# Optimization experiments

Measured on AMD Instinct MI355X. Metric: run time of the kernel, lower is better.

## Reference

```python
"""One inference step of a hybrid diffusion / flow-matching backbone (DEPTH layers, shared weights).

Layer (for both context and latent tokens; modulation vector = c for latents, c_ctx for context):
  x += 1/2 * g1 * SwiGLU1(adaLN(RMSNorm(x)))                       (macaron half-step FFN)
  x += g2 * W_out [ attn | hgrn2 | conv ](adaLN(RMSNorm(x)) @ W_in)  (parallel head groups)
  x += 1/2 * g3 * SwiGLU2(adaLN(RMSNorm(x)))                       (macaron half-step FFN)
Head groups of the D_MODEL mixing width: windowed GQA with sink logits + QK-norm (D/2),
bidirectional HGRN2 chunkwise recurrence (D/4), Conformer convolution module (D/4).
Context tokens read only context tokens; latent tokens read their window plus all context keys
(attention) and start each directional scan from the cached final context state.

Inputs:
  x_prompt  (BATCH, SEQ, D_MODEL)          context tokens of new requests (group i)
  x_sample  (DEC_BATCH, DEC_SEQ, D_MODEL)  noisy latent tokens on a GRID_W-wide grid (group ii)
  cache_k   (DEC_BATCH, DEPTH, N_KV_HEADS, PAST_LEN, HEAD_DIM)  QK-normed context keys
  cache_v   (DEC_BATCH, DEPTH, N_KV_HEADS, PAST_LEN, HEAD_DIM)  context values
  state_rec (DEC_BATCH, DEPTH, 2, N_REC_HEADS, REC_DK, REC_DV)  final context HGRN2 states [fwd, bwd]
  c         (DEC_BATCH, D_MODEL)           conditioning vectors of the latent requests
  then weights (stacked over DEPTH).
Output tuple:
  (y_prompt  (BATCH, SEQ, D_MODEL),
   y_sample  (DEC_BATCH, DEC_SEQ, D_MODEL),
   new_cache_k   (BATCH, DEPTH, N_KV_HEADS, SEQ, HEAD_DIM),
   new_cache_v   (BATCH, DEPTH, N_KV_HEADS, SEQ, HEAD_DIM),
   new_state_rec (BATCH, DEPTH, 2, N_REC_HEADS, REC_DK, REC_DV))
"""
import jax, jax.numpy as jnp
from jax import lax
import numpy as np

D_MODEL = 2048
BATCH = 32
SEQ = 256
DEPTH = 2
DEC_BATCH = 2
DEC_SEQ = 4096
PAST_LEN = 512

GRID_W = 64
HEAD_DIM = 128
D_ATTN = D_MODEL // 2
N_Q_HEADS = D_ATTN // HEAD_DIM
N_KV_HEADS = max(1, N_Q_HEADS // 4)
Q_PER_KV = N_Q_HEADS // N_KV_HEADS
WINDOW = 128
ATTN_BLOCK = 128
ATTN_SCALE = HEAD_DIM ** -0.5
ROPE_BASE = 10000.0
MASK_VALUE = -1e30
D_REC = D_MODEL // 4
REC_DK = 128
REC_DV = 128
N_REC_HEADS = D_REC // REC_DV
D_REC_K = N_REC_HEADS * REC_DK
REC_CHUNK = 32
CONV_CH = D_MODEL // 4
CONV_WIDTH = 31
D_MIX = D_ATTN + D_REC + CONV_CH
D_FF = 256 * ((8 * D_MODEL // 3 + 255) // 256)
N_MOD = 9
EPS = 1e-6
GATE_FLOOR = 1e-30
IN_SIZES = (D_ATTN, N_KV_HEADS * HEAD_DIM, N_KV_HEADS * HEAD_DIM, D_REC_K, D_REC_K, D_REC_K, D_REC, D_REC, CONV_CH, CONV_CH)
IN_COLS = sum(IN_SIZES)
IN_SPLITS = tuple(int(s) for s in np.cumsum(IN_SIZES)[:-1])


F32 = jnp.float32


def rms_norm(x, g):
    xf = x.astype(F32)
    y = xf * lax.rsqrt(jnp.mean(xf * xf, axis=-1, keepdims=True) + EPS)
    return (y * g.astype(F32)).astype(x.dtype)


def layer_norm(x, g, b):
    xf = x.astype(F32)
    mu = jnp.mean(xf, axis=-1, keepdims=True)
    var = jnp.mean(jnp.square(xf - mu), axis=-1, keepdims=True)
    y = (xf - mu) * lax.rsqrt(var + EPS)
    return (y * g.astype(F32) + b.astype(F32)).astype(x.dtype)


def swiglu(h, w_in, w_out):
    a, b = jnp.split(h @ w_in, 2, axis=-1)
    return (jax.nn.silu(a) * b) @ w_out


def axial_rope(x):
    n = x.shape[-2]
    rows = n // GRID_W
    row = jnp.repeat(jnp.arange(rows), GRID_W)
    col = jnp.arange(rows * GRID_W) % GRID_W
    quarter = HEAD_DIM // 4
    half = HEAD_DIM // 2
    inv_freq = ROPE_BASE ** (-jnp.arange(quarter, dtype=F32) / quarter)
    xf = x.astype(F32)

    def rotate(xh, pos):
        ang = pos.astype(F32)[:, None] * inv_freq
        cos, sin = jnp.cos(ang), jnp.sin(ang)
        x1, x2 = xh[..., :quarter], xh[..., quarter:]
        return jnp.concatenate([x1 * cos - x2 * sin, x1 * sin + x2 * cos], axis=-1)

    out = jnp.concatenate([rotate(xf[..., :half], row), rotate(xf[..., half:], col)], axis=-1)
    return out.astype(x.dtype)


def sink_attend(s, v, sink):
    sk = sink.astype(F32)[None, :, :, None, None]
    m = jnp.maximum(jnp.max(s, axis=-1, keepdims=True), sk)
    p = jnp.exp(s - m)
    den = jnp.sum(p, axis=-1, keepdims=True) + jnp.exp(sk - m)
    return jnp.einsum('bkgqs,bksd->bkgqd', p, v) / den


def context_attention(q, k, v, sink):
    B, KV, G, T, HD = q.shape
    nb = T // ATTN_BLOCK
    kf, vf = k.astype(F32), v.astype(F32)
    qb = q.astype(F32).reshape(B, KV, G, nb, ATTN_BLOCK, HD).transpose(3, 0, 1, 2, 4, 5)

    def block(qi):
        s = jnp.einsum('bkgqd,bksd->bkgqs', qi, kf) * ATTN_SCALE
        return sink_attend(s, vf, sink)

    o = lax.map(block, qb)
    return o.transpose(1, 2, 3, 0, 4, 5).reshape(B, KV, G, T, HD)


def latent_attention(q, k, v, k_ctx, v_ctx, sink):
    B, KV, G, N, HD = q.shape
    nb = N // ATTN_BLOCK
    span = 3 * ATTN_BLOCK
    pad = ((0, 0), (0, 0), (ATTN_BLOCK, ATTN_BLOCK), (0, 0))
    kp = jnp.pad(k.astype(F32), pad)
    vp = jnp.pad(v.astype(F32), pad)
    kc, vc = k_ctx.astype(F32), v_ctx.astype(F32)
    qb = q.astype(F32).reshape(B, KV, G, nb, ATTN_BLOCK, HD).transpose(3, 0, 1, 2, 4, 5)

    def block(args):
        i, qi = args
        start = i * ATTN_BLOCK
        ki = lax.dynamic_slice_in_dim(kp, start, span, axis=2)
        vi = lax.dynamic_slice_in_dim(vp, start, span, axis=2)
        qpos = start + jnp.arange(ATTN_BLOCK)
        kpos = start - ATTN_BLOCK + jnp.arange(span)
        valid = (jnp.abs(qpos[:, None] - kpos[None, :]) <= WINDOW) & (kpos >= 0) & (kpos < N)
        s_loc = jnp.where(valid, jnp.einsum('bkgqd,bksd->bkgqs', qi, ki) * ATTN_SCALE, MASK_VALUE)
        s_ctx = jnp.einsum('bkgqd,bksd->bkgqs', qi, kc) * ATTN_SCALE
        return sink_attend(jnp.concatenate([s_loc, s_ctx], axis=-1), jnp.concatenate([vi, vc], axis=2), sink)

    o = lax.map(block, (jnp.arange(nb), qb))
    return o.transpose(1, 2, 3, 0, 4, 5).reshape(B, KV, G, N, HD)


def forget_gate(z, lb):
    z = z.astype(F32)
    lb = lb.astype(F32)
    f = lb + (1.0 - lb) * jax.nn.sigmoid(z)
    log_f = jnp.log(jnp.maximum(f, GATE_FLOOR))
    k = (1.0 - lb) * jax.nn.sigmoid(-z)
    return k, log_f


def hgrn_scan(q, k, v, log_f, s0):
    B, H, T, DK = q.shape
    nc = T // REC_CHUNK
    causal = jnp.tril(jnp.ones((REC_CHUNK, REC_CHUNK), dtype=bool))[:, :, None]

    def to_chunks(a):
        return a.reshape(B, H, nc, REC_CHUNK, a.shape[-1]).transpose(2, 0, 1, 3, 4)

    def step(S, inp):
        qc, kc, vc, lc = inp
        cum = jnp.cumsum(lc, axis=-2)
        o_inter = jnp.einsum('bhtd,bhde->bhte', qc * jnp.exp(cum), S)
        diff = cum[:, :, :, None, :] - cum[:, :, None, :, :]
        decay = jnp.where(causal, jnp.exp(jnp.where(causal, diff, 0.0)), 0.0)
        a = jnp.einsum('bhtd,bhsd,bhtsd->bhts', qc, kc, decay)
        o = o_inter + jnp.einsum('bhts,bhse->bhte', a, vc)
        last = cum[:, :, -1:, :]
        S_new = jnp.exp(last[:, :, 0, :])[..., None] * S + jnp.einsum('bhsd,bhse->bhde', kc * jnp.exp(last - cum), vc)
        return S_new, o

    S, o = lax.scan(step, s0, (to_chunks(q), to_chunks(k), to_chunks(v), to_chunks(log_f)))
    return o.transpose(1, 2, 0, 3, 4).reshape(B, H, T, v.shape[-1]), S


def rec_bidir(q, k_f, k_b, lf_f, lf_b, v, s0_f, s0_b):
    o_f, s_f = hgrn_scan(q, k_f, v, lf_f, s0_f)
    rev = lambda a: jnp.flip(a, axis=2)
    o_b, s_b = hgrn_scan(rev(q), rev(k_b), rev(v), rev(lf_b), s0_b)
    return o_f + rev(o_b), s_f, s_b


def conv_module(a, b, w, bias, ln_g, ln_b):
    h = a * jax.nn.sigmoid(b)
    half = CONV_WIDTH // 2
    h = lax.conv_general_dilated(h, w[:, None, :].astype(h.dtype), window_strides=(1,), padding=[(half, half)],
                                 dimension_numbers=('NWC', 'WIO', 'NWC'), feature_group_count=CONV_CH)
    h = layer_norm(h + bias, ln_g, ln_b)
    return jax.nn.silu(h)


def mixer(h, P, l, lb_l, ctx):
    B, T, _ = h.shape
    dt = h.dtype
    zq, zk, zv, rq, rf_f, rf_b, ri, rg, ca, cb = jnp.split(h @ P['w_in'][l], IN_SPLITS, axis=-1)
    q = rms_norm(zq.reshape(B, T, N_KV_HEADS, Q_PER_KV, HEAD_DIM), P['q_norm_g'][l]).transpose(0, 2, 3, 1, 4)
    k = rms_norm(zk.reshape(B, T, N_KV_HEADS, HEAD_DIM), P['k_norm_g'][l]).transpose(0, 2, 1, 3)
    v = zv.reshape(B, T, N_KV_HEADS, HEAD_DIM).transpose(0, 2, 1, 3)
    sink = P['attn_sink'][l].reshape(N_KV_HEADS, Q_PER_KV)
    heads = lambda a, d: a.reshape(B, T, N_REC_HEADS, d).transpose(0, 2, 1, 3).astype(F32)
    lb = lb_l.reshape(2, N_REC_HEADS, 1, REC_DK)
    qr = heads(rq, REC_DK)
    vr = heads(ri, REC_DV)
    kf, lf_f = forget_gate(heads(rf_f, REC_DK), lb[0])
    kb, lf_b = forget_gate(heads(rf_b, REC_DK), lb[1])
    if ctx is None:
        attn = context_attention(q, k, v, sink)
        zero = jnp.zeros((B, N_REC_HEADS, REC_DK, REC_DV), F32)
        rec, s_f, s_b = rec_bidir(qr, kf, kb, lf_f, lf_b, vr, zero, zero)
        new_ctx = (k, v, jnp.stack([s_f, s_b], axis=1).astype(dt))
    else:
        k_ctx, v_ctx, s_ctx = ctx
        attn = latent_attention(axial_rope(q), axial_rope(k), v, k_ctx, v_ctx, sink)
        rec, _, _ = rec_bidir(qr, kf, kb, lf_f, lf_b, vr, s_ctx[:, 0].astype(F32), s_ctx[:, 1].astype(F32))
        new_ctx = None
    attn = attn.transpose(0, 3, 1, 2, 4).reshape(B, T, D_ATTN).astype(dt)
    rec = rms_norm(rec.transpose(0, 2, 1, 3), P['rec_norm_g'][l]).reshape(B, T, D_REC).astype(dt) * jax.nn.silu(rg)
    conv = conv_module(ca, cb, P['conv_w'][l], P['conv_b'][l], P['conv_ln_g'][l], P['conv_ln_b'][l])
    out = jnp.concatenate([attn, rec, conv], axis=-1) @ P['w_out'][l]
    return out, new_ctx


def trunk_layer(x, cond, P, l, lb_l, ctx):
    mod = (jax.nn.silu(cond) @ P['w_ada'][l] + P['b_ada'][l])[:, None, :]
    sh1, sc1, g1, sh2, sc2, g2, sh3, sc3, g3 = jnp.split(mod, N_MOD, axis=-1)
    h = rms_norm(x, P['norm_g'][l, 0]) * (1 + sc1) + sh1
    x = x + 0.5 * g1 * swiglu(h, P['w_ffn_in'][l, 0], P['w_ffn_out'][l, 0])
    h = rms_norm(x, P['norm_g'][l, 1]) * (1 + sc2) + sh2
    mix, new_ctx = mixer(h, P, l, lb_l, ctx)
    x = x + g2 * mix
    h = rms_norm(x, P['norm_g'][l, 2]) * (1 + sc3) + sh3
    x = x + 0.5 * g3 * swiglu(h, P['w_ffn_in'][l, 1], P['w_ffn_out'][l, 1])
    return x, new_ctx


def setup_inputs(seed: int = 0) -> dict:
    key = jax.random.key(seed)
    ks = jax.random.split(key, 24)
    nrm = lambda k, shape, s: jax.random.normal(k, shape, F32) * s
    return {
        'x_prompt': nrm(ks[0], (BATCH, SEQ, D_MODEL), 1.0),
        'x_sample': nrm(ks[1], (DEC_BATCH, DEC_SEQ, D_MODEL), 1.0),
        'cache_k': nrm(ks[2], (DEC_BATCH, DEPTH, N_KV_HEADS, PAST_LEN, HEAD_DIM), 1.0),
        'cache_v': nrm(ks[3], (DEC_BATCH, DEPTH, N_KV_HEADS, PAST_LEN, HEAD_DIM), 1.0),
        'state_rec': nrm(ks[4], (DEC_BATCH, DEPTH, 2, N_REC_HEADS, REC_DK, REC_DV), 0.5),
        'c': nrm(ks[5], (DEC_BATCH, D_MODEL), 1.0),
        'c_ctx': nrm(ks[6], (D_MODEL,), 1.0),
        'w_ada': nrm(ks[7], (DEPTH, D_MODEL, N_MOD * D_MODEL), 0.5 * D_MODEL ** -0.5),
        'b_ada': nrm(ks[8], (DEPTH, N_MOD * D_MODEL), 0.02),
        'norm_g': 1.0 + nrm(ks[9], (DEPTH, 3, D_MODEL), 0.05),
        'w_ffn_in': nrm(ks[10], (DEPTH, 2, D_MODEL, 2 * D_FF), D_MODEL ** -0.5),
        'w_ffn_out': nrm(ks[11], (DEPTH, 2, D_FF, D_MODEL), D_FF ** -0.5),
        'w_in': nrm(ks[12], (DEPTH, D_MODEL, IN_COLS), D_MODEL ** -0.5),
        'w_out': nrm(ks[13], (DEPTH, D_MIX, D_MODEL), D_MIX ** -0.5),
        'q_norm_g': 1.0 + nrm(ks[14], (DEPTH, HEAD_DIM), 0.05),
        'k_norm_g': 1.0 + nrm(ks[15], (DEPTH, HEAD_DIM), 0.05),
        'attn_sink': nrm(ks[16], (DEPTH, N_Q_HEADS), 0.5),
        'rec_lb_logits': nrm(ks[17], (DEPTH, 2, D_REC_K), 0.5),
        'rec_norm_g': 1.0 + nrm(ks[18], (DEPTH, N_REC_HEADS, REC_DV), 0.05),
        'conv_w': nrm(ks[19], (DEPTH, CONV_WIDTH, CONV_CH), CONV_WIDTH ** -0.5),
        'conv_b': nrm(ks[20], (DEPTH, CONV_CH), 0.02),
        'conv_ln_g': 1.0 + nrm(ks[21], (DEPTH, CONV_CH), 0.05),
        'conv_ln_b': nrm(ks[22], (DEPTH, CONV_CH), 0.02),
    }


def reference(x_prompt, x_sample, cache_k, cache_v, state_rec, c, c_ctx, w_ada, b_ada, norm_g, w_ffn_in, w_ffn_out,
              w_in, w_out, q_norm_g, k_norm_g, attn_sink, rec_lb_logits, rec_norm_g, conv_w, conv_b, conv_ln_g, conv_ln_b):
    P = {'w_ada': w_ada, 'b_ada': b_ada, 'norm_g': norm_g, 'w_ffn_in': w_ffn_in, 'w_ffn_out': w_ffn_out,
         'w_in': w_in, 'w_out': w_out, 'q_norm_g': q_norm_g, 'k_norm_g': k_norm_g, 'attn_sink': attn_sink,
         'rec_norm_g': rec_norm_g, 'conv_w': conv_w, 'conv_b': conv_b, 'conv_ln_g': conv_ln_g, 'conv_ln_b': conv_ln_b}
    p_lb = jax.nn.softmax(rec_lb_logits.astype(F32), axis=0)
    lb_all = jnp.cumsum(p_lb, axis=0) - p_lb[:1]

    h = x_prompt
    ks, vs, ss = [], [], []
    for l in range(DEPTH):
        h, (k_l, v_l, s_l) = trunk_layer(h, c_ctx[None, :], P, l, lb_all[l], None)
        ks.append(k_l)
        vs.append(v_l)
        ss.append(s_l)
    y_prompt = h
    new_cache_k = jnp.stack(ks, axis=1)
    new_cache_v = jnp.stack(vs, axis=1)
    new_state_rec = jnp.stack(ss, axis=1)

    h = x_sample
    for l in range(DEPTH):
        h, _ = trunk_layer(h, c, P, l, lb_all[l], (cache_k[:, l], cache_v[:, l], state_rec[:, l]))
    y_sample = h
    return (y_prompt, y_sample, new_cache_k, new_cache_v, new_state_rec)
```

## Files before the change

kernel.hip:

```cpp
#include <hip/hip_runtime.h>
#include <cstdio>
#include <cstdint>
#ifndef MK_N_LAUNCHES
#define MK_N_LAUNCHES 1
#endif
namespace pg8 {
#define PG8_LAS __attribute__((address_space(3)))
typedef unsigned short bf16_t;
typedef short bf16x8 __attribute__((ext_vector_type(8)));
typedef float f32x4 __attribute__((ext_vector_type(4)));
typedef unsigned u32x4 __attribute__((ext_vector_type(4)));
constexpr int BM = 256, BK = 64, HALF = 128, HTB = HALF * BK * 2  , STAGE_BYTES = 8 * HTB, NXCD = 8, WGM = 8;

__host__ __device__ __forceinline__ int lds_byte(int r, int c) { const int st = (r >> 4) * 2 + (c >> 5), rr = r & 15, cc = c & 31, ob = rr * 64 + cc * 2; return st * 1024 + (ob ^ (((ob >> 9) & 1) << 5)); }
__host__ __device__ __forceinline__ void stage_rc(int b, int& R, int& C) { const int st = b / 1024, sb = b % 1024, swz = sb ^ (((sb >> 9) & 1) << 5); R = (st >> 1) * 16 + swz / 64; C = (st & 1) * 32 + (swz % 64) / 2; }
__host__ __device__ __forceinline__ int perm32(int rho) { const int n = rho >> 4, i = rho & 15; return 8 * (i >> 2) + 4 * n + (i & 3); }

struct Unit { int pm, pn; };
struct Gemm { const bf16_t* A; const bf16_t* Bt; int M, N, K; };

struct StaticOrder {
    int nM, nN, nwg, G, c;
    __host__ __device__ void init(int M, int N, int G_, int c_) { nM = M / BM; nN = N / BM; nwg = nM * nN; G = G_; c = c_; }
    __host__ __device__ bool next(int i, Unit& u) const {
        const long L = (long)i * G + c; if (L >= nwg) return false;
        int wgid = (int)L; { const int q = nwg / NXCD, r = nwg % NXCD, xcd = wgid % NXCD, off = wgid / NXCD; wgid = (xcd < r ? xcd * (q + 1) : r * (q + 1) + (xcd - r) * q) + off; }
        const int nig = WGM * nN, gid = wgid / nig, fm = gid * WGM, gsz = (nM - fm) < WGM ? (nM - fm) : WGM;
        u.pm = fm + ((wgid % nig) % gsz); u.pn = (wgid % nig) / gsz; return true;
    }
    __device__ __forceinline__ void a_ready(const Unit&) const {}
    __device__ __forceinline__ void done(const Unit&) const {}
};
__device__ __forceinline__ unsigned cvt_pk_bf16(float lo, float hi) { unsigned r; asm volatile("v_cvt_pk_bf16_f32 %0, %1, %2" : "=v"(r) : "v"(lo), "v"(hi)); return r; }
template <class Epi, class Sched, bool ALIGN_EPI = false, bool SP2 = false>
__device__ __forceinline__ void gemm_phase(PG8_LAS unsigned char* lds, const Gemm g, const Sched& S, const Epi& E) {
    int tid_ = threadIdx.x; asm volatile("" : "+v"(tid_)); const int tid = tid_, wid = __builtin_amdgcn_readfirstlane(tid >> 6), lane = tid & 63, wr = wid >> 2, wc = wid & 3, fr = lane & 15, fq = lane >> 4;
    const int K = g.K, nt = K / BK;
    unsigned voffA[2], voffB[2];
#pragma unroll
    for (int i = 0; i < 2; ++i) { int R, C; stage_rc(tid * 16 + i * 8192, R, C); const int Rb = Epi::PERM ? ((R & ~31) + perm32(R & 31)) : R;
        voffA[i] = (unsigned)(R * K + C) * 2u; voffB[i] = (unsigned)(Rb * K + C) * 2u; }
    const size_t kstep = (size_t)(BK * 2);
    const size_t hstep = (size_t)HALF * K * 2;
    const size_t tstep = 2 * hstep;
    const unsigned ldsw = (unsigned)wid * 1024u;
    const int aoff = lds_byte(wr * 64 + fr, fq * 8), boff = lds_byte(wc * 32 + fr, fq * 8);
#define PG8_SA(b, h) (((b) * 2 + (h)) * HTB)
#define PG8_SB(b, h) ((4 + (b) * 2 + (h)) * HTB)
#define PG8_STAGE(bufoff, gbase, voff) do { _Pragma("unroll") for (int _i = 0; _i < 2; ++_i) \
        __builtin_amdgcn_global_load_lds((const unsigned*)((const char*)(gbase) + (voff)[_i]), (PG8_LAS unsigned*)(lds + (bufoff) + ldsw + _i * 8192), 16, 0, 0); } while (0)
#define PG8_LDA(dst, b, h) do { _Pragma("unroll") for (int m = 0; m < 4; ++m) _Pragma("unroll") for (int k = 0; k < 2; ++k) dst[m][k] = *(const PG8_LAS bf16x8*)(lds + PG8_SA(b, h) + aoff + m * 2048 + k * 1024); } while (0)
#define PG8_LDB(dst, b, h) do { _Pragma("unroll") for (int n = 0; n < 2; ++n) _Pragma("unroll") for (int k = 0; k < 2; ++k) dst[n][k] = *(const PG8_LAS bf16x8*)(lds + PG8_SB(b, h) + boff + n * 2048 + k * 1024); } while (0)
#define PG8_MMA(ai, bj, At, Bt) do { __builtin_amdgcn_s_setprio(1); _Pragma("unroll") for (int m = 0; m < 4; ++m) _Pragma("unroll") for (int n = 0; n < 2; ++n) _Pragma("unroll") for (int k = 0; k < 2; ++k) \
        acc[ai][bj][m][n] = __builtin_amdgcn_mfma_f32_16x16x32_bf16(Bt[n][k], At[m][k], acc[ai][bj][m][n], 0, 0, 0); __builtin_amdgcn_s_setprio(0); } while (0)
#define PG8_WAIT_V(n) asm volatile("s_waitcnt vmcnt(" #n ")" ::: "memory")
#define PG8_WAIT_L(n) asm volatile("s_waitcnt lgkmcnt(" #n ")" ::: "memory")
#define PG8_BAR __builtin_amdgcn_s_barrier()
#define PG8_SCHED __builtin_amdgcn_sched_barrier(0)
    Unit cur, nxt; int ui = 0;
    if (!S.next(0, cur)) return;
    f32x4 acc[2][2][4][2];
#pragma unroll
    for (int a = 0; a < 2; ++a)
#pragma unroll
        for (int b = 0; b < 2; ++b)
#pragma unroll
            for (int m = 0; m < 4; ++m)
#pragma unroll
                for (int n = 0; n < 2; ++n) acc[a][b][m][n] = (f32x4){0.f, 0.f, 0.f, 0.f};
    bf16x8 At[4][2], B0[2][2], B1[2][2];
    const char* cA = (const char*)g.A + (size_t)cur.pm * tstep; const char* cB = (const char*)g.Bt + (size_t)cur.pn * tstep;
    S.a_ready(cur);
    if constexpr (SP2) {
        PG8_STAGE(PG8_SB(0, 0), cB, voffB); PG8_STAGE(PG8_SB(0, 1), cB + hstep, voffB); PG8_STAGE(PG8_SA(0, 0), cA, voffA); PG8_STAGE(PG8_SA(0, 1), cA + hstep, voffA);
        if (wr == 1) PG8_BAR;
        PG8_WAIT_V(2); PG8_BAR;
        PG8_STAGE(PG8_SB(1, 0), cB + kstep, voffB); PG8_STAGE(PG8_SA(1, 0), cA + kstep, voffA); PG8_STAGE(PG8_SB(1, 1), cB + hstep + kstep, voffB);
        PG8_WAIT_V(6); PG8_BAR;
    } else {
        PG8_STAGE(PG8_SB(0, 0), cB, voffB); PG8_STAGE(PG8_SA(0, 0), cA, voffA); PG8_STAGE(PG8_SB(0, 1), cB + hstep, voffB); PG8_STAGE(PG8_SA(0, 1), cA + hstep, voffA);
        if (wr == 1) PG8_BAR;
        PG8_WAIT_V(4); PG8_BAR;
        PG8_STAGE(PG8_SB(1, 0), cB + kstep, voffB); PG8_STAGE(PG8_SA(1, 0), cA + kstep, voffA); PG8_STAGE(PG8_SB(1, 1), cB + hstep + kstep, voffB);
        PG8_WAIT_V(6); PG8_BAR;
    }
    for (;;) {
        const bool has_next = S.next(ui + 1, nxt);
        const char* nA = has_next ? (const char*)g.A + (size_t)nxt.pm * tstep : cA; const char* nB = has_next ? (const char*)g.Bt + (size_t)nxt.pn * tstep : cB;
        for (int t = 0; t < nt; t += 2) {
            const bool last = (t == nt - 2);
            const char* a1 = cA + (size_t)(t + 1) * kstep;
            const char* a2 = last ? nA : cA + (size_t)(t + 2) * kstep; const char* b2 = last ? nB : cB + (size_t)(t + 2) * kstep;
            const char* a3 = a2 + kstep; const char* b3 = b2 + kstep;
            if (last && has_next) S.a_ready(nxt);
            if constexpr (SP2) {
            PG8_LDB(B0, 0, 0); PG8_LDB(B1, 0, 1); PG8_SCHED; PG8_LDA(At, 0, 0); PG8_STAGE(PG8_SA(1, 1), a1 + hstep, voffA);
            PG8_WAIT_V(8); PG8_WAIT_L(0); PG8_BAR; PG8_MMA(0, 0, At, B0); PG8_MMA(0, 1, At, B1); PG8_BAR; PG8_SCHED;
            PG8_LDA(At, 0, 1); PG8_STAGE(PG8_SB(0, 0), b2, voffB); PG8_STAGE(PG8_SB(0, 1), b2 + hstep, voffB); PG8_STAGE(PG8_SA(0, 0), a2, voffA);
            PG8_WAIT_V(8); PG8_WAIT_L(0); PG8_BAR; PG8_MMA(1, 0, At, B0); PG8_MMA(1, 1, At, B1); PG8_BAR; PG8_SCHED;
            PG8_LDB(B0, 1, 0); PG8_LDB(B1, 1, 1); PG8_SCHED; PG8_LDA(At, 1, 0); PG8_STAGE(PG8_SA(0, 1), a2 + hstep, voffA);
            PG8_WAIT_V(8); PG8_WAIT_L(0); PG8_BAR; PG8_MMA(0, 0, At, B0); PG8_MMA(0, 1, At, B1); PG8_BAR; PG8_SCHED;
            PG8_LDA(At, 1, 1); PG8_STAGE(PG8_SB(1, 0), b3, voffB); PG8_STAGE(PG8_SB(1, 1), b3 + hstep, voffB); PG8_STAGE(PG8_SA(1, 0), a3, voffA);
            PG8_WAIT_V(8); PG8_WAIT_L(0); PG8_BAR; PG8_MMA(1, 0, At, B0); PG8_MMA(1, 1, At, B1); PG8_BAR; PG8_SCHED;
            } else {
            PG8_LDB(B0, 0, 0); PG8_SCHED; PG8_LDA(At, 0, 0); PG8_STAGE(PG8_SA(1, 1), a1 + hstep, voffA);
            PG8_WAIT_L(8); PG8_BAR; PG8_WAIT_L(0); PG8_MMA(0, 0, At, B0); PG8_BAR; PG8_SCHED;
            PG8_LDB(B1, 0, 1); PG8_STAGE(PG8_SB(0, 0), b2, voffB);
            PG8_BAR; PG8_WAIT_L(0); PG8_MMA(0, 1, At, B1); PG8_BAR;
            PG8_LDA(At, 0, 1); PG8_STAGE(PG8_SA(0, 0), a2, voffA);
            PG8_BAR; PG8_WAIT_L(0); PG8_MMA(1, 0, At, B0); PG8_BAR; PG8_SCHED;
            PG8_STAGE(PG8_SB(0, 1), b2 + hstep, voffB);
            PG8_WAIT_V(6); PG8_BAR; PG8_MMA(1, 1, At, B1); PG8_BAR;
            PG8_LDB(B0, 1, 0); PG8_SCHED; PG8_LDA(At, 1, 0); PG8_STAGE(PG8_SA(0, 1), a2 + hstep, voffA);
            PG8_WAIT_L(8); PG8_BAR; PG8_WAIT_L(0); PG8_MMA(0, 0, At, B0); PG8_BAR; PG8_SCHED;
            PG8_LDB(B1, 1, 1); PG8_STAGE(PG8_SB(1, 0), b3, voffB);
            PG8_BAR; PG8_WAIT_L(0); PG8_MMA(0, 1, At, B1); PG8_BAR;
            PG8_LDA(At, 1, 1); PG8_STAGE(PG8_SA(1, 0), a3, voffA);
            PG8_BAR; PG8_WAIT_L(0); PG8_MMA(1, 0, At, B0); PG8_BAR; PG8_SCHED;
            PG8_STAGE(PG8_SB(1, 1), b3 + hstep, voffB);
            PG8_WAIT_V(6); PG8_BAR; PG8_MMA(1, 1, At, B1); PG8_BAR;
            }
        }
        if constexpr (ALIGN_EPI) { if (wr == 0) PG8_BAR; }
        if constexpr (!Epi::AFTER_DRAIN) { E(acc, cur, wr, wc, fr, fq); S.done(cur); }
        if (!has_next) break;
#pragma unroll
        for (int a = 0; a < 2; ++a)
#pragma unroll
            for (int b = 0; b < 2; ++b)
#pragma unroll
                for (int m = 0; m < 4; ++m)
#pragma unroll
                    for (int n = 0; n < 2; ++n) acc[a][b][m][n] = (f32x4){0.f, 0.f, 0.f, 0.f};
        cur = nxt; cA = nA; cB = nB; ++ui;
        if constexpr (ALIGN_EPI) { if (wr == 1) PG8_BAR; }
    }
    PG8_WAIT_V(0);
    if constexpr (!ALIGN_EPI) { if (wr == 0) PG8_BAR; }
    PG8_BAR;
    if constexpr (Epi::AFTER_DRAIN) { E.fused(acc, cur, wr, wc, fr, fq, lds, wid, lane); S.done(cur); }
#undef PG8_SA
#undef PG8_SB
#undef PG8_STAGE
#undef PG8_LDA
#undef PG8_LDB
#undef PG8_MMA
#undef PG8_WAIT_V
#undef PG8_WAIT_L
#undef PG8_BAR
#undef PG8_SCHED
}
}

constexpr int DM = 2048, NTOK = 16384, NCTX = 8192, CTX_T = 256, LAT_T = 4096, PAST = 512;
constexpr int DFF = 5632, NFF2 = 11264, INC = 5120, MODW = 18432;
constexpr int ZQ = 0, ZK = 1024, ZV = 1280, ZRQ = 1536, ZRF = 2048, ZRB = 2560, ZRI = 3072, ZRG = 3584, ZCA = 4096, ZCB = 4608;
constexpr float EPS = 1e-6f;
constexpr size_t OUT_Y = 0, OUT_CK = 33554432, OUT_CV = 37748736, OUT_ST = 41943040, OUT_TOTAL = 50331648;
constexpr size_t MiB = 1u << 20;
constexpr size_t WS_CTL = 0, WS_MOD = 1 * MiB, CTL_ZERO_BYTES = 2 * MiB;
constexpr size_t WS_WFI = 2 * MiB;
constexpr size_t WS_WFO = 178 * MiB;
constexpr size_t WS_WIN = 266 * MiB;
constexpr size_t WS_WOUT = 306 * MiB;
constexpr size_t WS_H = 322 * MiB;
constexpr size_t WS_MIX = 386 * MiB;
constexpr size_t WS_Z = 450 * MiB;
constexpr size_t WS_US = 770 * MiB;
constexpr size_t WS_DEC = 1026 * MiB;
constexpr size_t WS_Q = 1028 * MiB;
constexpr size_t WS_K = 1060 * MiB;
constexpr size_t WS_V = 1068 * MiB;
constexpr size_t WS_CK = 1076 * MiB;
constexpr size_t WS_CV = 1077 * MiB;
constexpr size_t WS_END = 1078 * MiB;
constexpr int CW_BAR = 4096;
constexpr int RING_BYTES = 131072, LDSCTL_OFF = RING_BYTES, LDS_BYTES = 147456;

#define GAS __attribute__((address_space(1)))
#define LAS __attribute__((address_space(3)))
typedef unsigned short bf16;
typedef unsigned v4u __attribute__((ext_vector_type(4)));
typedef unsigned v2u __attribute__((ext_vector_type(2)));
typedef float f32x4 __attribute__((ext_vector_type(4)));
typedef float f32x2 __attribute__((ext_vector_type(2)));
typedef short bf16x8 __attribute__((ext_vector_type(8)));
#define LDS_WAIT() asm volatile("s_waitcnt lgkmcnt(0)" ::: "memory")
#define VM_WAIT() asm volatile("s_waitcnt vmcnt(0)" ::: "memory")
__device__ __forceinline__ unsigned pk2(float lo, float hi) { return pg8::cvt_pk_bf16(lo, hi); }
__device__ __forceinline__ unsigned short f2bf(float f) { return (unsigned short)(pg8::cvt_pk_bf16(f, 0.f) & 0xffffu); }
__device__ __forceinline__ float sigm(float x) { return __builtin_amdgcn_rcpf(1.f + __expf(-x)); }
__device__ __forceinline__ float siluf(float x) { return x * __builtin_amdgcn_rcpf(1.f + __expf(-x)); }
__device__ __forceinline__ float wave_sum(float v) {
#pragma unroll
    for (int o = 1; o < 64; o <<= 1) v += __shfl_xor(v, o);
    return v;
}

namespace pg8 {
struct EpiF32 {
    static constexpr bool PERM = false, AFTER_DRAIN = false;
    float* C; int ldc;
    __device__ __forceinline__ void operator()(const f32x4 (&acc)[2][2][4][2], const Unit& u, int wr, int wc, int fr, int fq) const {
        const int row0 = u.pm * BM + wr * 64 + fr, col0 = u.pn * BM + wc * 32 + 4 * fq;
#pragma unroll
        for (int ai = 0; ai < 2; ++ai)
#pragma unroll
            for (int m = 0; m < 4; ++m) { float* rowp = C + (size_t)(row0 + ai * HALF + m * 16) * ldc + col0;
#pragma unroll
                for (int bj = 0; bj < 2; ++bj)
#pragma unroll
                    for (int n = 0; n < 2; ++n) *(f32x4*)(rowp + bj * HALF + n * 16) = acc[ai][bj][m][n]; }
    }
};
struct EpiSwiGLU {
    static constexpr bool PERM = true, AFTER_DRAIN = false;
    bf16_t* O; int ldc;
    __device__ __forceinline__ void operator()(const f32x4 (&acc)[2][2][4][2], const Unit& u, int wr, int wc, int fr, int fq) const {
        const int row0 = u.pm * BM + wr * 64 + fr, col0 = u.pn * HALF + wc * 32 + 8 * fq;
#pragma unroll
        for (int ai = 0; ai < 2; ++ai)
#pragma unroll
            for (int m = 0; m < 4; ++m) { bf16_t* rowp = O + (size_t)(row0 + ai * HALF + m * 16) * ldc + col0;
                float v[8];
#pragma unroll
                for (int n = 0; n < 2; ++n)
#pragma unroll
                    for (int j = 0; j < 4; ++j) { const float a = acc[ai][0][m][n][j], b = acc[ai][1][m][n][j];
                        v[n * 4 + j] = a * __builtin_amdgcn_rcpf(1.f + __expf(-a)) * b; }
                u32x4 w; w.x = cvt_pk_bf16(v[0], v[1]); w.y = cvt_pk_bf16(v[2], v[3]); w.z = cvt_pk_bf16(v[4], v[5]); w.w = cvt_pk_bf16(v[6], v[7]);
                *(u32x4*)rowp = w; }
    }
};
struct EpiResid {
    static constexpr bool PERM = false, AFTER_DRAIN = false;
    float* X; const float* gm; const float* gb; float scale;
    __device__ __forceinline__ void operator()(const f32x4 (&acc)[2][2][4][2], const Unit& u, int wr, int wc, int fr, int fq) const {
        const int row0 = u.pm * BM + wr * 64 + fr, col0 = u.pn * BM + wc * 32 + 4 * fq;
        const int cond = u.pm < 32 ? 0 : 1 + ((u.pm - 32) >> 4);
        const float* g0 = gm + (size_t)cond * 2 * 18432;
        f32x4 gv[2][2];
#pragma unroll
        for (int bj = 0; bj < 2; ++bj)
#pragma unroll
            for (int n = 0; n < 2; ++n) gv[bj][n] = (*(const f32x4*)(g0 + col0 + bj * HALF + n * 16) + *(const f32x4*)(gb + col0 + bj * HALF + n * 16)) * scale;
#pragma unroll
        for (int ai = 0; ai < 2; ++ai)
#pragma unroll
            for (int m = 0; m < 4; ++m) { float* rowp = X + (size_t)(row0 + ai * HALF + m * 16) * 2048 + col0;
#pragma unroll
                for (int bj = 0; bj < 2; ++bj)
#pragma unroll
                    for (int n = 0; n < 2; ++n) { f32x4* p = (f32x4*)(rowp + bj * HALF + n * 16); *p = *p + gv[bj][n] * acc[ai][bj][m][n]; }
                asm volatile("" ::: "memory"); }
    }
};
}
#define XB_TMO      128
#define XB_XCNT(j)  (256  + 64 * (j))
#define XB_XSUB(j)  (1280 + 64 * (j))
#define XB_XGEN(j)  (2304 + 64 * (j))
#define XB_TOP      3328
#define XB_TOPGEN   3392
#define XCD_BAR_WORDS 3456
#define XB_SPIN_CAP (1u << 18)

__device__ __forceinline__ unsigned xb_ld(unsigned* p)              { return __hip_atomic_load(p, __ATOMIC_RELAXED, __HIP_MEMORY_SCOPE_AGENT); }
__device__ __forceinline__ unsigned xb_add(unsigned* p, unsigned v) { return __hip_atomic_fetch_add(p, v, __ATOMIC_RELAXED, __HIP_MEMORY_SCOPE_AGENT); }
__device__ __forceinline__ unsigned xb_xcc_id() { return (unsigned)__builtin_amdgcn_s_getreg((3 << 11) | 20) & 0xFu; }
#define XB_SPIN(cond, bar) do { unsigned _sp = 0; while (cond) { __builtin_amdgcn_s_sleep(1); \
    if ((++_sp & 255u) == 0u) { if (xb_ld(&(bar)[XB_TMO])) break; if (_sp > XB_SPIN_CAP) { atomicAdd(&(bar)[XB_TMO], 1u); break; } } } } while (0)

struct XcdBarrier {
    unsigned* bar; unsigned x;
    volatile LAS unsigned* st;
};

__device__ __forceinline__ XcdBarrier xcd_barrier_post(unsigned* bar, volatile LAS unsigned* st) {
    XcdBarrier b; b.bar = bar; b.x = xb_xcc_id(); b.st = st;
    if (threadIdx.x == 0) (void)xb_add(&bar[XB_XCNT(b.x)], 1u);
    return b;
}
__device__ __forceinline__ void xcd_barrier_complete(unsigned* bar, unsigned x, unsigned& nloc, unsigned& nx) {
    const unsigned G = gridDim.x * gridDim.y * gridDim.z;
    unsigned sum, cnt, mine, sp = 0u;
    for (;;) {
        sum = 0u; cnt = 0u; mine = 0u;
#pragma unroll
        for (unsigned j = 0; j < 16; ++j) { const unsigned c = xb_ld(&bar[XB_XCNT(j)]); sum += c; cnt += (c > 0u) ? 1u : 0u; mine = (j == x) ? c : mine; }
        if (sum == G) break;
        __builtin_amdgcn_s_sleep(1);
        if ((++sp & 255u) == 0u) { if (xb_ld(&bar[XB_TMO])) break; if (sp > XB_SPIN_CAP) { atomicAdd(&bar[XB_TMO], 1u); break; } }
    }
    nloc = mine > 0u ? mine : 1u; nx = cnt > 0u ? cnt : 1u;
}

__device__ __forceinline__ void xcd_barrier(const XcdBarrier& b) {
    asm volatile("s_waitcnt vmcnt(0)" ::: "memory");
    __syncthreads();
    if (threadIdx.x == 0) {
        unsigned* bar = b.bar;
        __builtin_amdgcn_s_waitcnt(0);
        unsigned nloc = b.st[0], nx = b.st[1];
        if (nloc == 0u) { xcd_barrier_complete(bar, b.x, nloc, nx); b.st[0] = nloc; b.st[1] = nx; }
        const unsigned old = xb_add(&bar[XB_XSUB(b.x)], 1u);
        const unsigned gen = old / nloc;
        if (old + 1u == (gen + 1u) * nloc) {
            __builtin_amdgcn_fence(__ATOMIC_RELEASE, "agent");
            asm volatile("s_waitcnt vmcnt(0)" ::: "memory");
            const unsigned og = xb_add(&bar[XB_TOP], 1u);
            const unsigned tg = og / nx;
            if (og + 1u == (tg + 1u) * nx) xb_add(&bar[XB_TOPGEN], 1u);
            else XB_SPIN(xb_ld(&bar[XB_TOPGEN]) == tg, bar);
            __builtin_amdgcn_fence(__ATOMIC_ACQUIRE, "agent");
            xb_add(&bar[XB_XGEN(b.x)], 1u);
            asm volatile("s_waitcnt vmcnt(0)" ::: "memory");
        } else {
            XB_SPIN(xb_ld(&bar[XB_XGEN(b.x)]) == gen, bar);
            __builtin_amdgcn_fence(__ATOMIC_ACQUIRE, "agent");
            asm volatile("s_waitcnt vmcnt(0)" ::: "memory");
        }
    }
    __syncthreads();
}

namespace att {
constexpr int D = 128, NW = 8, QBLK = 32, KVBLK = 64;
constexpr float SCALE = 0.088388347648318440f;
constexpr float THR = 8.f;
#ifndef ATT_SDEPTH
#define ATT_SDEPTH 1
#endif
constexpr int SDEPTH = ATT_SDEPTH;
constexpr int LDQ = 1024, LDK = 256, LDO = 2048;
constexpr size_t SHM_V = KVBLK * D * 2, SHM_K = KVBLK * D * 2, SHM_ATTN = 2 * SHM_V + 2 * SHM_K + NW * 64 * 4;
using s16x4  = __attribute__((ext_vector_type(4))) short;
using f32x16 = __attribute__((ext_vector_type(16))) float;
#define KSWZ(row, colB) ((row) * 256 + ((colB) ^ (((row) & 7) << 4)))
#define SBAR() __builtin_amdgcn_sched_barrier(0)
__device__ __forceinline__ int crow(int r, int hi) { return (r & 3) + 8 * (r >> 2) + 4 * hi; }
__device__ __forceinline__ unsigned cvtpk(float lo, float hi) { unsigned r; asm volatile("v_cvt_pk_bf16_f32 %0, %1, %2" : "=v"(r) : "v"(lo), "v"(hi)); return r; }

__device__ __forceinline__ void partialSM(f32x16& p0, f32x16& p1, float& m_reg, float& mn, float& alpha) {
  constexpr float C = SCALE * 1.4426950408889634f;
  float pmax = p0[0]; for (int r = 1; r < 16; ++r) pmax = fmaxf(pmax, p0[r]); for (int r = 0; r < 16; ++r) pmax = fmaxf(pmax, p1[r]);
  { auto rr = __builtin_amdgcn_permlane32_swap(__float_as_uint(pmax), __float_as_uint(pmax), false, false);
    pmax = fmaxf(__uint_as_float(rr[0]), __uint_as_float(rr[1])); }
  if (__builtin_expect(__all(pmax - m_reg <= THR / SCALE), 1)) { mn = m_reg; alpha = 1.f; }
  else { mn = fmaxf(m_reg, pmax); alpha = __builtin_amdgcn_exp2f((m_reg - mn) * C); m_reg = mn; }
  float mnC = -mn * C;
  for (int r = 0; r < 16; ++r) p0[r] = fmaf(p0[r], C, mnC); for (int r = 0; r < 16; ++r) p1[r] = fmaf(p1[r], C, mnC);
  for (int r = 0; r < 16; ++r) p0[r] = __builtin_amdgcn_exp2f(p0[r]);
}
__device__ __forceinline__ void finishSM(f32x16& p0, f32x16& p1, float alpha, float& l_reg, bf16x8& pa0, bf16x8& pa1, bf16x8& pa2, bf16x8& pa3) {
  for (int r = 0; r < 16; ++r) p1[r] = __builtin_amdgcn_exp2f(p1[r]);
  float ps = 0; for (int r = 0; r < 16; ++r) ps += p0[r]; for (int r = 0; r < 16; ++r) ps += p1[r];
  { auto rr = __builtin_amdgcn_permlane32_swap(__float_as_uint(ps), __float_as_uint(ps), false, false);
    ps = __uint_as_float(rr[0]) + __uint_as_float(rr[1]); }
  l_reg = l_reg * alpha + ps;
#define PK4(P, BASE, OUT) do { unsigned a0 = cvtpk(P[BASE + 0], P[BASE + 1]), a1 = cvtpk(P[BASE + 2], P[BASE + 3]);   \
    unsigned b0 = cvtpk(P[BASE + 4], P[BASE + 5]), b1 = cvtpk(P[BASE + 6], P[BASE + 7]);                              \
    auto r0 = __builtin_amdgcn_permlane32_swap(a0, b0, false, false); auto r1 = __builtin_amdgcn_permlane32_swap(a1, b1, false, false); \
    v4u w = {r0[0], r1[0], r0[1], r1[1]}; OUT = *reinterpret_cast<bf16x8*>(&w); } while (0)
  PK4(p0, 0, pa0); PK4(p0, 8, pa1); PK4(p1, 0, pa2); PK4(p1, 8, pa3);
#undef PK4
}
__device__ __forceinline__ void qkt(f32x16& p0, f32x16& p1, const bf16* Ks, const bf16x8* qr, int r32, int hi) {
  p0 = f32x16{}; p1 = f32x16{};
  for (int d0 = 0; d0 < 8; ++d0) { int cb = (d0 * 16 + hi * 8) * 2;
    bf16x8 b0 = *reinterpret_cast<const bf16x8*>((const char*)Ks + KSWZ(r32, cb));
    bf16x8 b1 = *reinterpret_cast<const bf16x8*>((const char*)Ks + KSWZ(32 + r32, cb));
    p0 = __builtin_amdgcn_mfma_f32_32x32x16_bf16(b0, qr[d0], p0, 0, 0, 0);
    p1 = __builtin_amdgcn_mfma_f32_32x32x16_bf16(b1, qr[d0], p1, 0, 0, 0); }
}
__device__ __forceinline__ int v_st(int k, int c) { const int kk = (k & ~0xC) | ((k & 4) << 1) | ((k & 8) >> 1); return ((kk >> 3) * 4 + (c >> 5)) * 512 + ((kk & 7) * 32 + (c & 31)) * 2; }
__device__ __forceinline__ int v_rd_base(int lane) { return ((lane & 3) << 3) | (((lane >> 2) & 3) << 6) | (((lane >> 4) & 1) << 5) | (((lane >> 5) & 1) << 8); }
constexpr int v_rd_off(int d0, int ks, int half) { return d0 * 512 + ks * 4096 + half * 2048; }
template <int OFF> __device__ __forceinline__ s16x4 tr_read(int vb) {
  s16x4 r; asm volatile("ds_read_b64_tr_b16 %0, %1 offset:%2" : "=&v"(r) : "v"(vb), "i"(OFF) : "memory"); return r;
}
template <int D0> __device__ __forceinline__ void pv_one(f32x16& od, int vb, bf16x8 pa0, bf16x8 pa1, bf16x8 pa2, bf16x8 pa3) {
  const s16x4 l0 = tr_read<v_rd_off(D0, 0, 0)>(vb), h0 = tr_read<v_rd_off(D0, 0, 1)>(vb), l1 = tr_read<v_rd_off(D0, 1, 0)>(vb), h1 = tr_read<v_rd_off(D0, 1, 1)>(vb);
  const s16x4 l2 = tr_read<v_rd_off(D0, 2, 0)>(vb), h2 = tr_read<v_rd_off(D0, 2, 1)>(vb), l3 = tr_read<v_rd_off(D0, 3, 0)>(vb), h3 = tr_read<v_rd_off(D0, 3, 1)>(vb);
  asm volatile("s_waitcnt lgkmcnt(0)" ::: "memory"); SBAR();
#define PK(L, H) (bf16x8){L[0], L[1], L[2], L[3], H[0], H[1], H[2], H[3]}
  od = __builtin_amdgcn_mfma_f32_32x32x16_bf16(pa0, PK(l0, h0), od, 0, 0, 0);
  od = __builtin_amdgcn_mfma_f32_32x32x16_bf16(pa1, PK(l1, h1), od, 0, 0, 0);
  od = __builtin_amdgcn_mfma_f32_32x32x16_bf16(pa2, PK(l2, h2), od, 0, 0, 0);
  od = __builtin_amdgcn_mfma_f32_32x32x16_bf16(pa3, PK(l3, h3), od, 0, 0, 0);
#undef PK
}
__device__ __forceinline__ void pv_d0(f32x16* o, int vb, bf16x8 pa0, bf16x8 pa1, bf16x8 pa2, bf16x8 pa3) {
  pv_one<0>(o[0], vb, pa0, pa1, pa2, pa3); pv_one<1>(o[1], vb, pa0, pa1, pa2, pa3); pv_one<2>(o[2], vb, pa0, pa1, pa2, pa3); pv_one<3>(o[3], vb, pa0, pa1, pa2, pa3);
}
struct KVSrc { const bf16* Kl; const bf16* Vl; const bf16* Kc; const bf16* Vc; int nloc, kstart, nrows; };

__device__ __forceinline__ void attn_body(const bf16* __restrict__ Qb, const KVSrc src, bf16* __restrict__ Ob, int NT, float sink_raw, int qpos0, char* lds) {
  int tid_ = threadIdx.x; asm volatile("" : "+v"(tid_)); const int tid = tid_, wid = tid >> 6, lane = tid & 63, r32 = lane & 31, hi = lane >> 5;
  bf16* V_lds = (bf16*)lds; bf16* K_lds = (bf16*)(lds + 2 * SHM_V);
  float* ws = (float*)(lds + 2 * SHM_V + 2 * SHM_K) + wid * 64; float* li_l = ws; float* al_l = ws + 32;
  float m_reg = sink_raw, l_reg = 1.f; f32x16 o[4] = {}; bf16x8 qr[8];
  const bf16* Qw = Qb + (long)(wid * QBLK + r32) * LDQ + hi * 8;
#pragma unroll
  for (int d0 = 0; d0 < 8; ++d0) qr[d0] = *reinterpret_cast<const bf16x8*>(Qw + d0 * 16);
  const int sr = tid >> 4, sc = (tid & 15) * 8, vst0 = v_st(sr, sc), vst1 = v_st(32 + sr, sc);
  const int vb0 = (int)(uintptr_t)V_lds + v_rd_base(lane);
  const int qpos = qpos0 + wid * QBLK + r32;
  struct { bf16x8 vs0, vs1, ks0, ks1; } sr_[SDEPTH];
#define SLOAD(i, t) do { const bf16 *kp_, *vp_; int r0_, r1_; const int t_ = (t);                                                      \
    if (t_ < src.nloc) { const int k0_ = src.kstart + t_ * KVBLK; r0_ = k0_ + sr; r1_ = k0_ + 32 + sr;                                   \
      r0_ = r0_ < 0 ? 0 : (r0_ >= src.nrows ? src.nrows - 1 : r0_); r1_ = r1_ < 0 ? 0 : (r1_ >= src.nrows ? src.nrows - 1 : r1_); kp_ = src.Kl; vp_ = src.Vl; } \
    else { const int k0_ = (t_ - src.nloc) * KVBLK; r0_ = k0_ + sr; r1_ = k0_ + 32 + sr; kp_ = src.Kc; vp_ = src.Vc; }                  \
    sr_[i].vs0 = *reinterpret_cast<const bf16x8*>(vp_ + (long)r0_ * LDK + sc); sr_[i].vs1 = *reinterpret_cast<const bf16x8*>(vp_ + (long)r1_ * LDK + sc); \
    sr_[i].ks0 = *reinterpret_cast<const bf16x8*>(kp_ + (long)r0_ * LDK + sc); sr_[i].ks1 = *reinterpret_cast<const bf16x8*>(kp_ + (long)r1_ * LDK + sc); } while (0)
#define SWRITE(b, i) do { *(bf16x8*)((char*)V_lds + (b) * SHM_V + vst0) = sr_[i].vs0;          \
    *(bf16x8*)((char*)V_lds + (b) * SHM_V + vst1) = sr_[i].vs1; int kc = sc * 2;               \
    *(bf16x8*)((char*)K_lds + (b) * SHM_K + KSWZ(sr, kc)) = sr_[i].ks0;                       \
    *(bf16x8*)((char*)K_lds + (b) * SHM_K + KSWZ(32 + sr, kc)) = sr_[i].ks1; } while (0)
#define SWAIT() do { if constexpr (SDEPTH == 2) asm volatile("s_waitcnt vmcnt(4)" ::: "memory"); else asm volatile("s_waitcnt vmcnt(0)" ::: "memory"); } while (0)
#define RESC(a) do { if (__any((a) < 1.f)) { if (hi == 0) al_l[r32] = (a); asm volatile("s_waitcnt lgkmcnt(0)" ::: "memory"); \
    for (int d = 0; d < 4; ++d) for (int r = 0; r < 16; ++r) o[d][r] *= al_l[crow(r, hi)]; } } while (0)
#define MASK(P0, P1, t) do { const int t_ = (t); if (t_ < src.nloc) { const int kb_ = src.kstart + t_ * KVBLK;                           \
    _Pragma("unroll") for (int r = 0; r < 16; ++r) { const int k0_ = kb_ + crow(r, hi), k1_ = k0_ + 32;                                  \
      const int d0_ = qpos - k0_, d1_ = qpos - k1_;                                                                                     \
      const bool v0_ = (k0_ >= 0) && (k0_ < src.nrows) && (d0_ <= 128) && (d0_ >= -128);                                                 \
      const bool v1_ = (k1_ >= 0) && (k1_ < src.nrows) && (d1_ <= 128) && (d1_ >= -128);                                                 \
      P0[r] = v0_ ? P0[r] : -1e30f; P1[r] = v1_ ? P1[r] : -1e30f; } } } while (0)
  f32x16 pA0, pA1, pB0, pB1; float mnA, mnB, alA, alB; bf16x8 pa0, pa1, pa2, pa3;
  constexpr int SE = 0, SO = SDEPTH - 1;
  SLOAD(SE, 0); asm volatile("s_waitcnt vmcnt(0)" ::: "memory"); SWRITE(0, SE); __syncthreads();
  qkt(pA0, pA1, K_lds, qr, r32, hi); MASK(pA0, pA1, 0); partialSM(pA0, pA1, m_reg, mnA, alA);
  SLOAD(SO, 1); if constexpr (SDEPTH == 2) { if (2 < NT) SLOAD(SE, 2); }
  SWAIT(); SWRITE(1, SO); __syncthreads();
  for (int j = 1; j + 1 < NT; j += 2) {
    SBAR(); qkt(pB0, pB1, (bf16*)((char*)K_lds + SHM_K), qr, r32, hi);
    finishSM(pA0, pA1, alA, l_reg, pa0, pa1, pa2, pa3); SBAR();
    SLOAD(SO, j + SDEPTH); SBAR();
    pv_d0(o, vb0, pa0, pa1, pa2, pa3); MASK(pB0, pB1, j); partialSM(pB0, pB1, m_reg, mnB, alB);
    __syncthreads(); SWAIT(); SWRITE(0, SE);
    RESC(alB); __syncthreads();
    SBAR(); qkt(pA0, pA1, K_lds, qr, r32, hi);
    finishSM(pB0, pB1, alB, l_reg, pa0, pa1, pa2, pa3); SBAR();
    if (SDEPTH == 1 || j + 3 < NT) SLOAD(SE, j + 1 + SDEPTH); SBAR();
    pv_d0(o, vb0 + (int)SHM_V, pa0, pa1, pa2, pa3); MASK(pA0, pA1, j + 1); partialSM(pA0, pA1, m_reg, mnA, alA);
    __syncthreads(); SWAIT(); SWRITE(1, SO);
    RESC(alA); __syncthreads();
  }
  SBAR(); qkt(pB0, pB1, (bf16*)((char*)K_lds + SHM_K), qr, r32, hi);
  finishSM(pA0, pA1, alA, l_reg, pa0, pa1, pa2, pa3); SBAR();
  pv_d0(o, vb0, pa0, pa1, pa2, pa3); MASK(pB0, pB1, NT - 1); partialSM(pB0, pB1, m_reg, mnB, alB);
  __syncthreads(); RESC(alB);
  finishSM(pB0, pB1, alB, l_reg, pa0, pa1, pa2, pa3); SBAR();
  pv_d0(o, vb0 + (int)SHM_V, pa0, pa1, pa2, pa3);
  if (hi == 0) li_l[r32] = l_reg; asm volatile("s_waitcnt lgkmcnt(0)" ::: "memory");
  float rli[16];
#pragma unroll
  for (int r = 0; r < 16; ++r) rli[r] = __builtin_amdgcn_rcpf(li_l[crow(r, hi)]);
  bf16* Ow = Ob + (long)(wid * QBLK) * LDO;
#pragma unroll
  for (int r = 0; r < 16; ++r) { int orow = crow(r, hi);
    for (int d0 = 0; d0 < 4; ++d0) Ow[(long)orow * LDO + d0 * 32 + r32] = f2bf(o[d0][r] * rli[r]); }
  __syncthreads();
#undef SLOAD
#undef SWRITE
#undef SWAIT
#undef RESC
#undef MASK
}
}

struct Args { const float* in[23]; float* out; unsigned char* ws; int ph_lo, ph_hi; };
enum { I_XP = 0, I_XS, I_CK, I_CV, I_ST, I_C, I_CCTX, I_WADA, I_BADA, I_NG, I_WFI, I_WFO, I_WIN, I_WOUT, I_QG, I_KG, I_SINK, I_LB, I_RG, I_CW, I_CB, I_CLG, I_CLB };

__device__ __forceinline__ void transpose_item(const float* W, int K, int N, bf16* WT, LAS float* scr, int item, int lane, bool interleave) {
    const int nblk = N / 32, kb = item / nblk, nb = item % nblk, k0 = 64 * kb, n0 = 32 * nb;
    int dn0 = n0;
    if (interleave) { const int hh = n0 >= DFF ? 1 : 0, m = n0 - hh * DFF; dn0 = 256 * (m >> 7) + 128 * hh + (m & 127); }
#pragma unroll 8
    for (int i = 0; i < 32; ++i) { const int kk = 2 * i + (lane >> 5); scr[kk * 33 + (lane & 31)] = W[(size_t)(k0 + kk) * N + n0 + (lane & 31)]; }
    LDS_WAIT(); asm volatile("" ::: "memory");
    const int c = lane & 7;
#pragma unroll
    for (int j = 0; j < 4; ++j) { const int n = (lane >> 3) + 8 * j; const LAS float* s = scr + (8 * c) * 33 + n;
        v4u o; o.x = pk2(s[0 * 33], s[1 * 33]); o.y = pk2(s[2 * 33], s[3 * 33]); o.z = pk2(s[4 * 33], s[5 * 33]); o.w = pk2(s[6 * 33], s[7 * 33]);
        *(v4u*)(WT + (size_t)(dn0 + n) * K + k0 + 8 * c) = o; }
    LDS_WAIT(); asm volatile("" ::: "memory");
}

__device__ __forceinline__ void phase_p0(const Args& a, LAS unsigned char* lds, int vcu, int G) {
    int tid_ = threadIdx.x; asm volatile("" : "+v"(tid_)); const int tid = tid_, lane = tid & 63, wave = tid >> 6;
    unsigned char* ws = a.ws;
    {
        LAS float* scr = (LAS float*)(lds + wave * 16384);
        const int gw = vcu * 8 + wave, NGW = G * 8;
        constexpr int I_FI = 32 * 352, I_FO = 88 * 64, I_IN = 32 * 160, I_OUT = 32 * 64, I_LAYER = 2 * I_FI + 2 * I_FO + I_IN + I_OUT;
        for (int it = gw; it < 2 * I_LAYER; it += NGW) {
            const int l = it / I_LAYER; int r = it % I_LAYER;
            if (r < 2 * I_FI) { const int s = r / I_FI; r -= s * I_FI;
                transpose_item(a.in[I_WFI] + (size_t)(l * 2 + s) * DM * NFF2, DM, NFF2, (bf16*)(ws + WS_WFI) + (size_t)(l * 2 + s) * NFF2 * DM, scr, r, lane, true); continue; }
            r -= 2 * I_FI;
            if (r < 2 * I_FO) { const int s = r / I_FO; r -= s * I_FO;
                transpose_item(a.in[I_WFO] + (size_t)(l * 2 + s) * DFF * DM, DFF, DM, (bf16*)(ws + WS_WFO) + (size_t)(l * 2 + s) * DM * DFF, scr, r, lane, false); continue; }
            r -= 2 * I_FO;
            if (r < I_IN) { transpose_item(a.in[I_WIN] + (size_t)l * DM * INC, DM, INC, (bf16*)(ws + WS_WIN) + (size_t)l * INC * DM, scr, r, lane, false); continue; }
            r -= I_IN;
            transpose_item(a.in[I_WOUT] + (size_t)l * DM * DM, DM, DM, (bf16*)(ws + WS_WOUT) + (size_t)l * DM * DM, scr, r, lane, false);
        }
    }
    __syncthreads();
    {
        LAS float* scs = (LAS float*)lds;
        for (int i = tid; i < 3 * DM; i += 512) { const int cond = i / DM, k = i % DM; const float v = cond == 0 ? a.in[I_CCTX][k] : a.in[I_C][(cond - 1) * DM + k]; scs[i] = siluf(v); }
        __syncthreads();
        float* mod = (float*)(ws + WS_MOD);
        const int NIT = 18 * 128, it0 = (int)(((long)vcu * NIT) / G), it1 = (int)(((long)(vcu + 1) * NIT) / G);
        int cur = -1; float acc[3][4];
#pragma unroll
        for (int c = 0; c < 3; ++c)
#pragma unroll
            for (int j = 0; j < 4; ++j) acc[c][j] = 0.f;
        for (int it = it0; it <= it1; ++it) {
            const int lc = it < it1 ? it / 128 : -2;
            if (lc != cur) {
                if (cur >= 0) { const int l = cur / 9, cr = cur % 9;
#pragma unroll
                    for (int c = 0; c < 3; ++c)
#pragma unroll
                        for (int j = 0; j < 4; ++j) { atomicAdd(mod + (size_t)(c * 2 + l) * MODW + cr * 2048 + 4 * tid + j, acc[c][j]); acc[c][j] = 0.f; } }
                cur = lc;
            }
            if (it == it1) break;
            const int l = lc / 9, cr = lc % 9, ks = it % 128;
            const float* Wp = a.in[I_WADA] + ((size_t)l * DM + ks * 16) * MODW + cr * 2048 + 4 * tid;
#pragma unroll
            for (int kk = 0; kk < 16; ++kk) { const f32x4 w = *(const f32x4*)(Wp + (size_t)kk * MODW); const int k = ks * 16 + kk;
                const float s0 = scs[k], s1 = scs[DM + k], s2 = scs[2 * DM + k];
#pragma unroll
                for (int j = 0; j < 4; ++j) { acc[0][j] += s0 * w[j]; acc[1][j] += s1 * w[j]; acc[2][j] += s2 * w[j]; } }
        }
    }
    {
        const int gt = vcu * 512 + tid, NGT = G * 512;
        for (int i = gt; i < 2 * 65536; i += NGT) { const int which = i >> 16, g8 = i & 65535;
            const int dg = g8 & 15, pos = (g8 >> 4) & 511, kvh = (g8 >> 13) & 1, bl = g8 >> 14;
            const float* src = a.in[which ? I_CV : I_CK] + (size_t)g8 * 8;
            const f32x4 x0 = *(const f32x4*)src, x1 = *(const f32x4*)(src + 4);
            v4u o; o.x = pk2(x0[0], x0[1]); o.y = pk2(x0[2], x0[3]); o.z = pk2(x1[0], x1[1]); o.w = pk2(x1[2], x1[3]);
            *(v4u*)((bf16*)(ws + (which ? WS_CV : WS_CK)) + ((size_t)bl * 512 + pos) * 256 + kvh * 128 + dg * 8) = o; }
        f32x4* X4 = (f32x4*)a.out; const f32x4* P4 = (const f32x4*)a.in[I_XP]; const f32x4* S4 = (const f32x4*)a.in[I_XS];
        constexpr int HALF4 = NCTX * DM / 4;
        for (int i = gt; i < HALF4; i += NGT) { X4[i] = P4[i]; X4[HALF4 + i] = S4[i]; }
    }
}

__device__ __forceinline__ void phase_norm(const Args& a, int l, int s, int vcu, int G) {
    int tid_ = threadIdx.x; asm volatile("" : "+v"(tid_)); const int tid = tid_, lane = tid & 63, wave = tid >> 6;
    const float* X = a.out; bf16* H = (bf16*)(a.ws + WS_H);
    const float* mod = (const float*)(a.ws + WS_MOD); const float* bada = a.in[I_BADA] + (size_t)l * MODW;
    const float* ng = a.in[I_NG] + (size_t)(l * 3 + s) * DM;
    for (int row = vcu * 8 + wave; row < NTOK; row += G * 8) {
        const int cond = row < NCTX ? 0 : 1 + ((row - NCTX) >> 12);
        const float* m0 = mod + (size_t)(cond * 2 + l) * MODW;
        const f32x4* xr = (const f32x4*)(X + (size_t)row * DM) + lane;
        f32x4 v[8]; float ss = 0.f;
#pragma unroll
        for (int j = 0; j < 8; ++j) { v[j] = xr[64 * j]; ss += (v[j].x * v[j].x + v[j].y * v[j].y) + (v[j].z * v[j].z + v[j].w * v[j].w); }
        const float rstd = 1.0f / sqrtf(wave_sum(ss) * (1.f / DM) + EPS);
        v2u* o8 = (v2u*)(H + (size_t)row * DM) + lane;
#pragma unroll
        for (int j = 0; j < 8; ++j) { const int col = 4 * lane + 256 * j;
            const f32x4 g = *(const f32x4*)(ng + col);
            const f32x4 sh = *(const f32x4*)(m0 + (3 * s) * DM + col) + *(const f32x4*)(bada + (3 * s) * DM + col);
            const f32x4 sc = *(const f32x4*)(m0 + (3 * s + 1) * DM + col) + *(const f32x4*)(bada + (3 * s + 1) * DM + col);
            const f32x4 h = v[j] * rstd * g * (sc + 1.0f) + sh;
            v2u w; w.x = pk2(h.x, h.y); w.y = pk2(h.z, h.w); o8[64 * j] = w; }
    }
}

__device__ __forceinline__ float lb_val(const Args& a, int l, int dir, int ch) {
    if (l == 0) return 0.f;
    const float a0 = a.in[I_LB][dir * 512 + ch], a1 = a.in[I_LB][1024 + dir * 512 + ch];
    return 1.f / (1.f + expf(a0 - a1));
}
__device__ __forceinline__ void gate_fn(float z, float lb, float& k, float& lf) {
    const float sg = 1.f / (1.f + expf(-z)), sn = 1.f / (1.f + expf(z));
    const float f = lb + (1.f - lb) * sg;
    lf = logf(fmaxf(f, 1e-30f)); k = (1.f - lb) * sn;
}

__device__ __forceinline__ void phase_prep(const Args& a, int l, int vcu, int G) {
    int tid_ = threadIdx.x; asm volatile("" : "+v"(tid_)); const int tid = tid_, lane = tid & 63, wave = tid >> 6;
    const float* Z = (const float*)(a.ws + WS_Z);
    bf16* Qb = (bf16*)(a.ws + WS_Q); bf16* Kb = (bf16*)(a.ws + WS_K); bf16* Vb = (bf16*)(a.ws + WS_V);
    const int hf = lane >> 5, j = lane & 31, e1 = 64 * hf + j, e2 = e1 + 32;
    const float invf = exp2f(-(float)j * (13.287712379549449f / 32.f));
    const float qg1 = a.in[I_QG][l * 128 + e1], qg2 = a.in[I_QG][l * 128 + e2], kg1 = a.in[I_KG][l * 128 + e1], kg2 = a.in[I_KG][l * 128 + e2];
    for (int row = vcu * 8 + wave; row < NTOK; row += G * 8) {
        const float* z = Z + (size_t)row * INC;
        const bool lat = row >= NCTX;
        float cs = 1.f, sn = 0.f;
        if (lat) { const int p = (row - NCTX) & 4095; const int pos = hf ? (p & 63) : (p >> 6); const float ang = (float)pos * invf; cs = cosf(ang); sn = sinf(ang); }
#pragma unroll
        for (int hd = 0; hd < 10; ++hd) {
            const int base = hd < 8 ? ZQ + hd * 128 : ZK + (hd - 8) * 128;
            const float x1 = z[base + e1], x2 = z[base + e2];
            const float rstd = 1.0f / sqrtf(wave_sum(x1 * x1 + x2 * x2) * (1.f / 128.f) + EPS);
            float y1 = x1 * rstd * (hd < 8 ? qg1 : kg1), y2 = x2 * rstd * (hd < 8 ? qg2 : kg2);
            if (!lat && hd >= 8) { const int b = row >> 8, pos = row & 255; float* ck = a.out + OUT_CK + ((((size_t)b * 2 + l) * 2 + (hd - 8)) * 256 + pos) * 128; ck[e1] = y1; ck[e2] = y2; }
            if (lat) { const float r1 = y1 * cs - y2 * sn, r2 = y1 * sn + y2 * cs; y1 = r1; y2 = r2; }
            if (hd < 8) { bf16* q = Qb + (size_t)row * 1024 + hd * 128; q[e1] = f2bf(y1); q[e2] = f2bf(y2); }
            else { bf16* k = Kb + (size_t)row * 256 + (hd - 8) * 128; k[e1] = f2bf(y1); k[e2] = f2bf(y2); }
        }
        const f32x4 v = *(const f32x4*)(z + ZV + 4 * lane);
        v2u w; w.x = pk2(v.x, v.y); w.y = pk2(v.z, v.w); *((v2u*)(Vb + (size_t)row * 256) + lane) = w;
        if (!lat) { const int b = row >> 8, pos = row & 255, kvh = lane >> 5; *(f32x4*)(a.out + OUT_CV + ((((size_t)b * 2 + l) * 2 + kvh) * 256 + pos) * 128 + ((4 * lane) & 127)) = v; }
    }
}

__device__ __forceinline__ void phase_hgrn_a(const Args& a, LAS unsigned char* lds, int l, int vcu, int G) {
    int tid_ = threadIdx.x; asm volatile("" : "+v"(tid_)); const int tid = tid_, lane = tid & 63, wave = tid >> 6, fr = lane & 15, fq = lane >> 4;
    const float* Z = (const float*)(a.ws + WS_Z);
    float* US = (float*)(a.ws + WS_US); float* DEC = (float*)(a.ws + WS_DEC);
    LAS unsigned char* KT = lds;
    LAS unsigned char* VT = lds + 20480;
    for (int item = vcu; item < 2048; item += G) {
        const int gb = item >> 2, head = item & 3, row0 = gb * 32;
        if (tid < 256) {
            const int dir = tid >> 7, d = tid & 127;
            const int zcol = (dir ? ZRB : ZRF) + head * 128 + d;
            const float lb = lb_val(a, l, dir, head * 128 + d);
            float kk[32], cum[32]; float run = 0.f;
#pragma unroll
            for (int i = 0; i < 32; ++i) { const int p = dir ? 31 - i : i; float k, lf; gate_fn(Z[(size_t)(row0 + p) * INC + zcol], lb, k, lf); run += lf; kk[i] = k; cum[i] = run; }
#pragma unroll
            for (int i = 0; i < 32; i += 2) { const float va = kk[i] * expf(run - cum[i]), vb = kk[i + 1] * expf(run - cum[i + 1]);
                const int p = dir ? 30 - i : i;
                *(LAS unsigned*)(KT + (dir * 128 + d) * 80 + p * 2) = pk2(dir ? vb : va, dir ? va : vb); }
            DEC[((size_t)(dir * 512 + gb) * 4 + head) * 128 + d] = expf(run);
        } else {
            const int t2 = tid - 256, e = t2 & 127, ph = t2 >> 7;
#pragma unroll
            for (int i = 0; i < 16; i += 2) { const int p = ph * 16 + i;
                const float v0 = Z[(size_t)(row0 + p) * INC + ZRI + head * 128 + e], v1 = Z[(size_t)(row0 + p + 1) * INC + ZRI + head * 128 + e];
                *(LAS unsigned*)(VT + e * 80 + p * 2) = pk2(v0, v1); }
        }
        __syncthreads();
#pragma unroll
        for (int dir = 0; dir < 2; ++dir) {
            const bf16x8 af = *(const LAS bf16x8*)(KT + (dir * 128 + wave * 16 + fr) * 80 + fq * 16);
            float* Ub = US + ((size_t)(dir * 512 + gb) * 4 + head) * 16384;
#pragma unroll
            for (int et = 0; et < 8; ++et) {
                const bf16x8 bfv = *(const LAS bf16x8*)(VT + (et * 16 + fr) * 80 + fq * 16);
                f32x4 acc = {0.f, 0.f, 0.f, 0.f};
                acc = __builtin_amdgcn_mfma_f32_16x16x32_bf16(af, bfv, acc, 0, 0, 0);
#pragma unroll
                for (int i = 0; i < 4; ++i) Ub[(wave * 16 + 4 * fq + i) * 128 + et * 16 + fr] = acc[i];
            }
        }
        __syncthreads();
    }
}

__device__ __forceinline__ void phase_conv(const Args& a, LAS unsigned char* lds, int l, int vcu, int G) {
    int tid_ = threadIdx.x; asm volatile("" : "+v"(tid_)); const int tid = tid_, lane = tid & 63, wave = tid >> 6, ch = tid;
    const float* Z = (const float*)(a.ws + WS_Z); bf16* MIX = (bf16*)(a.ws + WS_MIX);
    LAS float* red = (LAS float*)lds;
    float w[31];
#pragma unroll
    for (int j = 0; j < 31; ++j) w[j] = a.in[I_CW][(size_t)(l * 31 + j) * 512 + ch];
    const float bias = a.in[I_CB][l * 512 + ch], lg = a.in[I_CLG][l * 512 + ch], lbb = a.in[I_CLB][l * 512 + ch];
    for (int gb = vcu; gb < 512; gb += G) {
        const int row0 = gb * 32;
        int s0, T; if (row0 < NCTX) { s0 = row0 & ~255; T = 256; } else { s0 = NCTX + ((row0 - NCTX) & ~4095); T = 4096; }
        float h[62];
#pragma unroll
        for (int i = 0; i < 62; ++i) { const int r = row0 - 15 + i; float v = 0.f;
            if (r >= s0 && r < s0 + T) { const float ca = Z[(size_t)r * INC + ZCA + ch], cb = Z[(size_t)r * INC + ZCB + ch]; v = ca * sigm(cb); }
            h[i] = v; }
        float o[32];
#pragma unroll
        for (int p = 0; p < 32; ++p) { float acc = bias;
#pragma unroll
            for (int j = 0; j < 31; ++j) acc += w[j] * h[p + j];
            o[p] = acc; }
#pragma unroll
        for (int p = 0; p < 32; ++p) { const float s1 = wave_sum(o[p]), s2 = wave_sum(o[p] * o[p]); if (lane == 0) { red[(wave * 32 + p) * 2] = s1; red[(wave * 32 + p) * 2 + 1] = s2; } }
        __syncthreads();
#pragma unroll
        for (int p = 0; p < 32; ++p) { float s1 = 0.f, s2 = 0.f;
#pragma unroll
            for (int wv = 0; wv < 8; ++wv) { s1 += red[(wv * 32 + p) * 2]; s2 += red[(wv * 32 + p) * 2 + 1]; }
            const float mu = s1 * (1.f / 512.f), var = fmaxf(s2 * (1.f / 512.f) - mu * mu, 0.f);
            const float y = (o[p] - mu) * (1.0f / sqrtf(var + EPS)) * lg + lbb;
            MIX[(size_t)(row0 + p) * DM + 1536 + ch] = f2bf(siluf(y)); }
        __syncthreads();
    }
}

__device__ __forceinline__ void phase_attn(const Args& a, unsigned char* lds_generic, int l, int vcu, int G) {
    const bf16* Qb = (const bf16*)(a.ws + WS_Q); const bf16* Kb = (const bf16*)(a.ws + WS_K); const bf16* Vb = (const bf16*)(a.ws + WS_V);
    bf16* MIX = (bf16*)(a.ws + WS_MIX);
    for (int item = vcu; item < 512; item += G) {
        if (item < 256) {
            const int b = item >> 3, h = item & 7, kvh = h >> 2; const size_t r0 = (size_t)b * 256;
            att::KVSrc src; src.Kl = nullptr; src.Vl = nullptr; src.Kc = Kb + r0 * 256 + kvh * 128; src.Vc = Vb + r0 * 256 + kvh * 128; src.nloc = 0; src.kstart = 0; src.nrows = 1;
            att::attn_body(Qb + r0 * 1024 + h * 128, src, MIX + r0 * DM + h * 128, 4, a.in[I_SINK][l * 8 + h] * (1.0f / att::SCALE), 0, (char*)lds_generic);
        } else {
            const int it = item - 256, b2 = it >> 7, h = (it >> 4) & 7, qi = it & 15, kvh = h >> 2; const size_t rb = (size_t)NCTX + (size_t)b2 * 4096;
            att::KVSrc src; src.Kl = Kb + rb * 256 + kvh * 128; src.Vl = Vb + rb * 256 + kvh * 128;
            src.Kc = (const bf16*)(a.ws + WS_CK) + ((size_t)(b2 * 2 + l) * 512) * 256 + kvh * 128; src.Vc = (const bf16*)(a.ws + WS_CV) + ((size_t)(b2 * 2 + l) * 512) * 256 + kvh * 128;
            src.nloc = 8; src.kstart = 256 * qi - 128; src.nrows = 4096;
            att::attn_body(Qb + (rb + 256 * qi) * 1024 + h * 128, src, MIX + (rb + 256 * qi) * DM + h * 128, 16, a.in[I_SINK][l * 8 + h] * (1.0f / att::SCALE), 256 * qi, (char*)lds_generic);
        }
    }
}

__device__ __forceinline__ void phase_hgrn_b(const Args& a, int l, int vcu, int G) {
    int tid_ = threadIdx.x; asm volatile("" : "+v"(tid_)); const int tid = tid_;
    float* US = (float*)(a.ws + WS_US); const float* DEC = (const float*)(a.ws + WS_DEC);
    for (int item = vcu; item < 256; item += G) {
        const int b = item >> 3, head = (item >> 1) & 3, dir = item & 1;
        f32x4 S[8];
#pragma unroll
        for (int j = 0; j < 8; ++j) S[j] = (f32x4){0.f, 0.f, 0.f, 0.f};
        for (int i = 0; i < 8; ++i) { const int cc = dir ? 7 - i : i, gb = b * 8 + cc;
            f32x4* U4 = (f32x4*)(US + ((size_t)(dir * 512 + gb) * 4 + head) * 16384); const float* dc = DEC + ((size_t)(dir * 512 + gb) * 4 + head) * 128;
#pragma unroll
            for (int j = 0; j < 8; ++j) { const int i4 = tid + 512 * j; const f32x4 u = U4[i4]; const float dd = dc[i4 >> 5]; U4[i4] = S[j]; S[j] = S[j] * dd + u; } }
        f32x4* O4 = (f32x4*)(a.out + OUT_ST + ((((size_t)b * 2 + l) * 2 + dir) * 4 + head) * 16384);
#pragma unroll
        for (int j = 0; j < 8; ++j) O4[tid + 512 * j] = S[j];
    }
    for (int item = vcu; item < 256; item += G) {
        const int combo = item >> 4, part = item & 15, b2 = combo >> 3, dir = (combo >> 2) & 1, head = combo & 3;
        const int flat = part * 1024 + tid * 2, d = flat >> 7;
        f32x2 S = *(const f32x2*)(a.in[I_ST] + ((((size_t)b2 * 2 + l) * 2 + dir) * 4 + head) * 16384 + flat);
        const int gb0 = 256 + b2 * 128;
#pragma unroll 8
        for (int i = 0; i < 128; ++i) { const int cc = dir ? 127 - i : i, gb = gb0 + cc;
            f32x2* U2 = (f32x2*)(US + ((size_t)(dir * 512 + gb) * 4 + head) * 16384 + flat);
            const float dd = DEC[((size_t)(dir * 512 + gb) * 4 + head) * 128 + d];
            const f32x2 u = *U2; *U2 = S; S = S * dd + u; }
    }
}

__device__ __forceinline__ void phase_hgrn_c(const Args& a, LAS unsigned char* lds, int l, int vcu, int G) {
    int tid_ = threadIdx.x; asm volatile("" : "+v"(tid_)); const int tid = tid_, lane = tid & 63, wave = tid >> 6, fr = lane & 15, fq = lane >> 4;
    const float* Z = (const float*)(a.ws + WS_Z); const float* US = (const float*)(a.ws + WS_US); bf16* MIX = (bf16*)(a.ws + WS_MIX);
    constexpr int QP = 272;
    constexpr int O_QX = 0, O_KX = 17408, O_VT = 34816, O_ST = 45056, O_AM = 110592, O_ER = 115712, O_RED = 116736;
    LAS unsigned char* QX = lds + O_QX;
    LAS unsigned char* KX = lds + O_KX;
    LAS unsigned char* VT = lds + O_VT;
    LAS unsigned char* ST = lds + O_ST;
    LAS unsigned char* AM = lds + O_AM;
    LAS float* ER = (LAS float*)(lds + O_ER);
    LAS float* RED = (LAS float*)(lds + O_RED);
    for (int item = vcu; item < 2048; item += G) {
        const int gb = item >> 2, head = item & 3, row0 = gb * 32;
        if (tid < 256) {
            const int dir = tid >> 7, d = tid & 127;
            const int zcol = (dir ? ZRB : ZRF) + head * 128 + d;
            const float lb = lb_val(a, l, dir, head * 128 + d);
            float kk[32], cum[32]; float run = 0.f;
#pragma unroll
            for (int i = 0; i < 32; ++i) { const int p = dir ? 31 - i : i; float k, lf; gate_fn(Z[(size_t)(row0 + p) * INC + zcol], lb, k, lf); run += lf; kk[i] = k; cum[i] = run; }
            const float ref = cum[15];
#pragma unroll
            for (int i = 0; i < 32; ++i) { const int p = dir ? 31 - i : i; const float q = Z[(size_t)(row0 + p) * INC + ZRQ + head * 128 + d];
                *(LAS bf16*)(QX + (dir * 32 + p) * QP + d * 2) = f2bf(q * expf(cum[i] - ref));
                *(LAS bf16*)(KX + (dir * 32 + p) * QP + d * 2) = f2bf(kk[i] * expf(ref - cum[i])); }
            ER[dir * 128 + d] = expf(ref);
        } else {
            const int t2 = tid - 256, e = t2 & 127, ph = t2 >> 7;
#pragma unroll
            for (int i = 0; i < 16; i += 2) { const int p = ph * 16 + i;
                const float v0 = Z[(size_t)(row0 + p) * INC + ZRI + head * 128 + e], v1 = Z[(size_t)(row0 + p + 1) * INC + ZRI + head * 128 + e];
                *(LAS unsigned*)(VT + e * 80 + p * 2) = pk2(v0, v1); }
        }
        __syncthreads();
#pragma unroll
        for (int dir = 0; dir < 2; ++dir) {
            const float* Sg = US + ((size_t)(dir * 512 + gb) * 4 + head) * 16384;
#pragma unroll 4
            for (int it = 0; it < 16; ++it) { const int pi = wave * 16 + it, eb = pi & 7, c = pi >> 3, e = eb * 16 + fr, d0 = 8 * c + 2 * fq;
                const float s0 = Sg[d0 * 128 + e] * ER[dir * 128 + d0], s1 = Sg[(d0 + 1) * 128 + e] * ER[dir * 128 + d0 + 1];
                *(LAS unsigned*)(ST + dir * 32768 + e * 256 + ((c ^ (e & 15)) * 16) + fq * 4) = pk2(s0, s1); }
        }
        {
            const int dir = wave >> 2, mt = (wave >> 1) & 1, nt = wave & 1;
            f32x4 acc = {0.f, 0.f, 0.f, 0.f};
#pragma unroll
            for (int kt = 0; kt < 4; ++kt) {
                const bf16x8 af = *(const LAS bf16x8*)(QX + (dir * 32 + mt * 16 + fr) * QP + kt * 64 + fq * 16);
                const bf16x8 bfv = *(const LAS bf16x8*)(KX + (dir * 32 + nt * 16 + fr) * QP + kt * 64 + fq * 16);
                acc = __builtin_amdgcn_mfma_f32_16x16x32_bf16(af, bfv, acc, 0, 0, 0); }
#pragma unroll
            for (int i = 0; i < 4; ++i) { const int p = mt * 16 + 4 * fq + i, pp = nt * 16 + fr; const bool keep = dir ? (pp >= p) : (pp <= p);
                *(LAS bf16*)(AM + (dir * 32 + p) * 80 + pp * 2) = f2bf(keep ? acc[i] : 0.f); }
        }
        __syncthreads();
        f32x4 o[2];
#pragma unroll
        for (int mt = 0; mt < 2; ++mt) { o[mt] = (f32x4){0.f, 0.f, 0.f, 0.f};
#pragma unroll
            for (int dir = 0; dir < 2; ++dir) {
#pragma unroll
                for (int kt = 0; kt < 4; ++kt) {
                    const bf16x8 af = *(const LAS bf16x8*)(QX + (dir * 32 + mt * 16 + fr) * QP + kt * 64 + fq * 16);
                    const bf16x8 bfv = *(const LAS bf16x8*)(ST + dir * 32768 + (wave * 16 + fr) * 256 + (((4 * kt + fq) ^ fr) * 16));
                    o[mt] = __builtin_amdgcn_mfma_f32_16x16x32_bf16(af, bfv, o[mt], 0, 0, 0); }
                const bf16x8 af = *(const LAS bf16x8*)(AM + (dir * 32 + mt * 16 + fr) * 80 + fq * 16);
                const bf16x8 bfv = *(const LAS bf16x8*)(VT + (wave * 16 + fr) * 80 + fq * 16);
                o[mt] = __builtin_amdgcn_mfma_f32_16x16x32_bf16(af, bfv, o[mt], 0, 0, 0);
            } }
#pragma unroll
        for (int mt = 0; mt < 2; ++mt)
#pragma unroll
            for (int i = 0; i < 4; ++i) { float ss = o[mt][i] * o[mt][i]; ss += __shfl_xor(ss, 1); ss += __shfl_xor(ss, 2); ss += __shfl_xor(ss, 4); ss += __shfl_xor(ss, 8);
                if (fr == 0) RED[wave * 32 + mt * 16 + 4 * fq + i] = ss; }
        __syncthreads();
        const int e = wave * 16 + fr; const float gn = a.in[I_RG][(size_t)(l * 4 + head) * 128 + e];
#pragma unroll
        for (int mt = 0; mt < 2; ++mt)
#pragma unroll
            for (int i = 0; i < 4; ++i) { const int p = mt * 16 + 4 * fq + i; float ss = 0.f;
#pragma unroll
                for (int wv = 0; wv < 8; ++wv) ss += RED[wv * 32 + p];
                const float rstd = 1.0f / sqrtf(ss * (1.f / 128.f) + EPS);
                const float rg = Z[(size_t)(row0 + p) * INC + ZRG + head * 128 + e];
                MIX[(size_t)(row0 + p) * DM + 1024 + head * 128 + e] = f2bf(o[mt][i] * rstd * gn * siluf(rg)); }
        __syncthreads();
    }
}

constexpr int N_PHASES = 25;
enum { K_ALL = 0, K_P0, K_NORM, K_FFI, K_FFO, K_WIN, K_MIXA, K_MIXB, K_MIXC, K_WOUT };
template <int KIND>
__global__ void __launch_bounds__(512, 2) mega_fwd(Args args) {
    extern __shared__ __attribute__((aligned(16))) unsigned char lds_raw[];
    LAS unsigned char* lds = (LAS unsigned char*)lds_raw;
    const int tid = threadIdx.x;
    const int G = gridDim.x; const int bx = blockIdx.x; const int vcu = (G % 8 == 0) ? (bx % 8) * (G / 8) + bx / 8 : bx;
    for (int u = tid; u < (LDS_BYTES - LDSCTL_OFF) / 4; u += 512) ((LAS unsigned*)(lds + LDSCTL_OFF))[u] = 0u;
    __syncthreads();
    const int lo = args.ph_lo, hi = args.ph_hi;
    XcdBarrier bar; bar.bar = (unsigned*)(args.ws + WS_CTL) + CW_BAR; bar.x = 0; bar.st = nullptr;
    if (hi - lo > 1) bar = xcd_barrier_post((unsigned*)(args.ws + WS_CTL) + CW_BAR, (volatile LAS unsigned*)(lds + LDSCTL_OFF + 64));
#define IN(k) (lo <= (k) && (k) < hi)
#define HAS(kind) (KIND == K_ALL || KIND == (kind))
#define SEAM(k) do { if (IN(k) && IN((k) + 1)) xcd_barrier(bar); } while (0)
    unsigned char* ws = args.ws;
    float* X = args.out;
    const float* mod = (const float*)(ws + WS_MOD);

    if (HAS(K_P0) && IN(0)) { phase_p0(args, lds, vcu, G); SEAM(0); }

    for (int l = 0; l < 2; ++l) {
        const int pb = 1 + 12 * l;
        const float* bada = args.in[I_BADA] + (size_t)l * MODW;
        if (HAS(K_NORM) && IN(pb + 0)) { phase_norm(args, l, 0, vcu, G); SEAM(pb + 0); }
        if (HAS(K_FFI) && IN(pb + 1)) {
            pg8::Gemm g{(const bf16*)(ws + WS_H), (const bf16*)(ws + WS_WFI) + (size_t)(l * 2 + 0) * NFF2 * DM, NTOK, NFF2, DM}; pg8::StaticOrder S; S.init(NTOK, NFF2, G, bx);
            pg8::EpiSwiGLU E{(bf16*)(ws + WS_Z), DFF};
            pg8::gemm_phase<pg8::EpiSwiGLU, pg8::StaticOrder, true, true>(lds, g, S, E);
            SEAM(pb + 1);
        }
        if (HAS(K_FFO) && IN(pb + 2)) {
            pg8::Gemm g{(const bf16*)(ws + WS_Z), (const bf16*)(ws + WS_WFO) + (size_t)(l * 2 + 0) * DM * DFF, NTOK, DM, DFF}; pg8::StaticOrder S; S.init(NTOK, DM, G, bx);
            pg8::EpiResid E{X, mod + (size_t)l * MODW + 2 * DM, bada + 2 * DM, 0.5f};
            pg8::gemm_phase<pg8::EpiResid, pg8::StaticOrder, true, true>(lds, g, S, E);
            SEAM(pb + 2);
        }
        if (HAS(K_NORM) && IN(pb + 3)) { phase_norm(args, l, 1, vcu, G); SEAM(pb + 3); }
        if (HAS(K_WIN) && IN(pb + 4)) {
            pg8::Gemm g{(const bf16*)(ws + WS_H), (const bf16*)(ws + WS_WIN) + (size_t)l * INC * DM, NTOK, INC, DM}; pg8::StaticOrder S; S.init(NTOK, INC, G, bx);
            pg8::EpiF32 E{(float*)(ws + WS_Z), INC};
            pg8::gemm_phase<pg8::EpiF32, pg8::StaticOrder, true, true>(lds, g, S, E);
            SEAM(pb + 4);
        }
        if (HAS(K_MIXA) && IN(pb + 5)) {
#ifndef NO_PREP
            phase_prep(args, l, vcu, G);
#endif
#ifndef NO_HGRNA
            phase_hgrn_a(args, lds, l, vcu, G);
#endif
#ifndef NO_CONV
            phase_conv(args, lds, l, vcu, G);
#endif
            SEAM(pb + 5); }
        if (HAS(K_MIXB) && IN(pb + 6)) {
#ifndef NO_ATTN
            phase_attn(args, lds_raw, l, vcu, G);
#endif
#ifndef NO_HGRNB
            phase_hgrn_b(args, l, vcu, G);
#endif
            SEAM(pb + 6); }
        if (HAS(K_MIXC) && IN(pb + 7)) { phase_hgrn_c(args, lds, l, vcu, G); SEAM(pb + 7); }
        if (HAS(K_WOUT) && IN(pb + 8)) {
            pg8::Gemm g{(const bf16*)(ws + WS_MIX), (const bf16*)(ws + WS_WOUT) + (size_t)l * DM * DM, NTOK, DM, DM}; pg8::StaticOrder S; S.init(NTOK, DM, G, bx);
            pg8::EpiResid E{X, mod + (size_t)l * MODW + 5 * DM, bada + 5 * DM, 1.0f};
            pg8::gemm_phase<pg8::EpiResid, pg8::StaticOrder, true, true>(lds, g, S, E);
            SEAM(pb + 8);
        }
        if (HAS(K_NORM) && IN(pb + 9)) { phase_norm(args, l, 2, vcu, G); SEAM(pb + 9); }
        if (HAS(K_FFI) && IN(pb + 10)) {
            pg8::Gemm g{(const bf16*)(ws + WS_H), (const bf16*)(ws + WS_WFI) + (size_t)(l * 2 + 1) * NFF2 * DM, NTOK, NFF2, DM}; pg8::StaticOrder S; S.init(NTOK, NFF2, G, bx);
            pg8::EpiSwiGLU E{(bf16*)(ws + WS_Z), DFF};
            pg8::gemm_phase<pg8::EpiSwiGLU, pg8::StaticOrder, true, true>(lds, g, S, E);
            SEAM(pb + 10);
        }
        if (HAS(K_FFO) && IN(pb + 11)) {
            pg8::Gemm g{(const bf16*)(ws + WS_Z), (const bf16*)(ws + WS_WFO) + (size_t)(l * 2 + 1) * DM * DFF, NTOK, DM, DFF}; pg8::StaticOrder S; S.init(NTOK, DM, G, bx);
            pg8::EpiResid E{X, mod + (size_t)l * MODW + 8 * DM, bada + 8 * DM, 0.5f};
            pg8::gemm_phase<pg8::EpiResid, pg8::StaticOrder, true, true>(lds, g, S, E);
            SEAM(pb + 11);
        }
    }
#undef IN
#undef HAS
#undef SEAM
}

extern "C" void kernel_launch(void* const* d_in, const int* in_sizes, int n_in, void* d_out, int out_size, void* d_ws, size_t ws_size, hipStream_t stream) {
    static int grid = 0;
    if (grid == 0) {
        if (n_in != 23 || (size_t)out_size != OUT_TOTAL || ws_size < WS_END) { fprintf(stderr, "kernel_launch: shape mismatch: n_in %d out %d ws %zu (need >= %zu); nothing launched\n", n_in, out_size, ws_size, (size_t)WS_END); grid = -1; return; }
        int dev = 0, cus = 0, per_cu = 0;
        if (hipGetDevice(&dev) != hipSuccess || hipDeviceGetAttribute(&cus, hipDeviceAttributeMultiprocessorCount, dev) != hipSuccess) { grid = -1; return; }
#if MK_N_LAUNCHES == 1
        const void* fns[1] = {(const void*)mega_fwd<K_ALL>};
#else
        const void* fns[9] = {(const void*)mega_fwd<K_P0>, (const void*)mega_fwd<K_NORM>, (const void*)mega_fwd<K_FFI>, (const void*)mega_fwd<K_FFO>, (const void*)mega_fwd<K_WIN>,
                              (const void*)mega_fwd<K_MIXA>, (const void*)mega_fwd<K_MIXB>, (const void*)mega_fwd<K_MIXC>, (const void*)mega_fwd<K_WOUT>};
#endif
        for (const void* f : fns) {
            if (hipFuncSetAttribute(f, hipFuncAttributeMaxDynamicSharedMemorySize, LDS_BYTES) != hipSuccess) { fprintf(stderr, "kernel_launch: hipFuncSetAttribute failed\n"); grid = -1; return; }
            if (hipOccupancyMaxActiveBlocksPerMultiprocessor(&per_cu, f, 512, LDS_BYTES) != hipSuccess || per_cu < 1) { fprintf(stderr, "kernel_launch: occupancy query says %d\n", per_cu); }
        }
        (void)hipGetLastError();
        grid = cus;
    }
    if (grid < 0) return;
    (void)hipMemsetAsync((char*)d_ws + WS_CTL, 0, CTL_ZERO_BYTES, stream);
    Args a{};
    for (int i = 0; i < 23; ++i) a.in[i] = (const float*)d_in[i];
    a.out = (float*)d_out; a.ws = (unsigned char*)d_ws;
#if MK_N_LAUNCHES == 1
    a.ph_lo = 0; a.ph_hi = N_PHASES;
    hipLaunchKernelGGL(mega_fwd<K_ALL>, dim3(grid), dim3(512), LDS_BYTES, stream, a);
#else
    static const int kind_of[12] = {K_NORM, K_FFI, K_FFO, K_NORM, K_WIN, K_MIXA, K_MIXB, K_MIXC, K_WOUT, K_NORM, K_FFI, K_FFO};
    for (int p = 0; p < N_PHASES; ++p) { a.ph_lo = p; a.ph_hi = p + 1; const int kind = p == 0 ? K_P0 : kind_of[(p - 1) % 12];
        switch (kind) {
            case K_P0:   hipLaunchKernelGGL(mega_fwd<K_P0>,   dim3(grid), dim3(512), LDS_BYTES, stream, a); break;
            case K_NORM: hipLaunchKernelGGL(mega_fwd<K_NORM>, dim3(grid), dim3(512), LDS_BYTES, stream, a); break;
            case K_FFI:  hipLaunchKernelGGL(mega_fwd<K_FFI>,  dim3(grid), dim3(512), LDS_BYTES, stream, a); break;
            case K_FFO:  hipLaunchKernelGGL(mega_fwd<K_FFO>,  dim3(grid), dim3(512), LDS_BYTES, stream, a); break;
            case K_WIN:  hipLaunchKernelGGL(mega_fwd<K_WIN>,  dim3(grid), dim3(512), LDS_BYTES, stream, a); break;
            case K_MIXA: hipLaunchKernelGGL(mega_fwd<K_MIXA>, dim3(grid), dim3(512), LDS_BYTES, stream, a); break;
            case K_MIXB: hipLaunchKernelGGL(mega_fwd<K_MIXB>, dim3(grid), dim3(512), LDS_BYTES, stream, a); break;
            case K_MIXC: hipLaunchKernelGGL(mega_fwd<K_MIXC>, dim3(grid), dim3(512), LDS_BYTES, stream, a); break;
            default:     hipLaunchKernelGGL(mega_fwd<K_WOUT>, dim3(grid), dim3(512), LDS_BYTES, stream, a); break;
        }
    }
#endif
}
```

Before: 7.238 ms.

## Fuse HGRN gate and conv GLU into W_in epilogue, restructure HGRN phases

Adds a specialised W_in GEMM epilogue that computes the HGRN2 forget-gate log-decay and key values and the conv GLU output directly. The W_in columns of the conv part are interleaved so that a/b pairs land in one tile, and the lower-bound values are precomputed once into the workspace. The HGRN chunk phases are reworked to use all threads with split prefix sums, to compute state updates as V^T K, and to keep chunk states in bf16 for direct MFMA operand loads. Conv layer-norm statistics now go through an LDS buffer instead of 32 serial wave reductions per tile. The change also adds a compile-time PROBE_DUP switch for duplicating phases, and storing intermediate states in bf16 may reduce precision.

New measurement: 6.465 ms. 10.7% less time.

```diff
diff --git a/kernel.hip b/kernel.hip
--- a/kernel.hip
+++ b/kernel.hip
@@ -151,6 +151,10 @@
 #undef PG8_SCHED
 }
 }
+#ifndef PROBE_DUP
+#define PROBE_DUP 0
+#endif
+#define REP(k) (PROBE_DUP == (k) ? 2 : 1)
 
 constexpr int DM = 2048, NTOK = 16384, NCTX = 8192, CTX_T = 256, LAT_T = 4096, PAST = 512;
 constexpr int DFF = 5632, NFF2 = 11264, INC = 5120, MODW = 18432;
@@ -173,7 +177,10 @@
 constexpr size_t WS_V = 1068 * MiB;
 constexpr size_t WS_CK = 1076 * MiB;
 constexpr size_t WS_CV = 1077 * MiB;
-constexpr size_t WS_END = 1078 * MiB;
+constexpr size_t WS_GLU = 1078 * MiB;
+constexpr size_t WS_ST16 = 1110 * MiB;
+constexpr size_t WS_END = 1238 * MiB;
+constexpr size_t WS_LBV = WS_MOD + 512 * 1024;
 constexpr int CW_BAR = 4096;
 constexpr int RING_BYTES = 131072, LDSCTL_OFF = RING_BYTES, LDS_BYTES = 147456;
 
@@ -211,6 +218,53 @@
                 for (int bj = 0; bj < 2; ++bj)
 #pragma unroll
                     for (int n = 0; n < 2; ++n) *(f32x4*)(rowp + bj * HALF + n * 16) = acc[ai][bj][m][n]; }
+    }
+};
+struct EpiWin {
+    static constexpr bool PERM = false, AFTER_DRAIN = false;
+    float* Z; const float* lbv; float* GLU;
+    __device__ __forceinline__ void operator()(const f32x4 (&acc)[2][2][4][2], const Unit& u, int wr, int wc, int fr, int fq) const {
+        const int row0 = u.pm * BM + wr * 64 + fr, col0 = u.pn * BM + wc * 32 + 4 * fq;
+        if (u.pn >= 8 && u.pn < 12) {
+            f32x4 lb[2][2];
+#pragma unroll
+            for (int bj = 0; bj < 2; ++bj)
+#pragma unroll
+                for (int n = 0; n < 2; ++n) lb[bj][n] = *(const f32x4*)(lbv + (col0 - 2048) + bj * HALF + n * 16);
+#pragma unroll
+            for (int ai = 0; ai < 2; ++ai)
+#pragma unroll
+                for (int m = 0; m < 4; ++m) { float* rowp = Z + (size_t)(row0 + ai * HALF + m * 16) * 5120 + col0;
+#pragma unroll
+                    for (int bj = 0; bj < 2; ++bj)
+#pragma unroll
+                        for (int n = 0; n < 2; ++n) { f32x4 kv, lv;
+#pragma unroll
+                            for (int j = 0; j < 4; ++j) { const float z = fminf(fmaxf(acc[ai][bj][m][n][j], -80.f), 80.f), lbj = lb[bj][n][j], ez = __expf(-z);
+                                const float sg = __builtin_amdgcn_rcpf(1.f + ez), sn = ez * sg;
+                                kv[j] = (1.f - lbj) * sn; lv[j] = __logf(fmaxf(lbj + (1.f - lbj) * sg, 1e-30f)); }
+                            *(f32x4*)(rowp + bj * HALF + n * 16) = kv; *(f32x4*)(rowp + 2048 + bj * HALF + n * 16) = lv; } }
+        } else if (u.pn >= 16) {
+            const int c0 = (u.pn - 16) * HALF + wc * 32 + 4 * fq;
+#pragma unroll
+            for (int ai = 0; ai < 2; ++ai)
+#pragma unroll
+                for (int m = 0; m < 4; ++m) { float* rowp = GLU + (size_t)(row0 + ai * HALF + m * 16) * 512 + c0;
+#pragma unroll
+                    for (int n = 0; n < 2; ++n) { f32x4 gv;
+#pragma unroll
+                        for (int j = 0; j < 4; ++j) { const float a = acc[ai][0][m][n][j], b = acc[ai][1][m][n][j]; gv[j] = a * __builtin_amdgcn_rcpf(1.f + __expf(-b)); }
+                        *(f32x4*)(rowp + n * 16) = gv; } }
+        } else {
+#pragma unroll
+            for (int ai = 0; ai < 2; ++ai)
+#pragma unroll
+                for (int m = 0; m < 4; ++m) { float* rowp = Z + (size_t)(row0 + ai * HALF + m * 16) * 5120 + col0;
+#pragma unroll
+                    for (int bj = 0; bj < 2; ++bj)
+#pragma unroll
+                        for (int n = 0; n < 2; ++n) *(f32x4*)(rowp + bj * HALF + n * 16) = acc[ai][bj][m][n]; }
+        }
     }
 };
 struct EpiSwiGLU {
@@ -472,10 +526,11 @@
 struct Args { const float* in[23]; float* out; unsigned char* ws; int ph_lo, ph_hi; };
 enum { I_XP = 0, I_XS, I_CK, I_CV, I_ST, I_C, I_CCTX, I_WADA, I_BADA, I_NG, I_WFI, I_WFO, I_WIN, I_WOUT, I_QG, I_KG, I_SINK, I_LB, I_RG, I_CW, I_CB, I_CLG, I_CLB };
 
-__device__ __forceinline__ void transpose_item(const float* W, int K, int N, bf16* WT, LAS float* scr, int item, int lane, bool interleave) {
+__device__ __forceinline__ void transpose_item(const float* W, int K, int N, bf16* WT, LAS float* scr, int item, int lane, int mode) {
     const int nblk = N / 32, kb = item / nblk, nb = item % nblk, k0 = 64 * kb, n0 = 32 * nb;
     int dn0 = n0;
-    if (interleave) { const int hh = n0 >= DFF ? 1 : 0, m = n0 - hh * DFF; dn0 = 256 * (m >> 7) + 128 * hh + (m & 127); }
+    if (mode == 1) { const int hh = n0 >= DFF ? 1 : 0, m = n0 - hh * DFF; dn0 = 256 * (m >> 7) + 128 * hh + (m & 127); }
+    if (mode == 2 && n0 >= ZCA) { const int hh = n0 >= ZCB ? 1 : 0, m = n0 - ZCA - hh * 512; dn0 = ZCA + 256 * (m >> 7) + 128 * hh + (m & 127); }
 #pragma unroll 8
     for (int i = 0; i < 32; ++i) { const int kk = 2 * i + (lane >> 5); scr[kk * 33 + (lane & 31)] = W[(size_t)(k0 + kk) * N + n0 + (lane & 31)]; }
     LDS_WAIT(); asm volatile("" ::: "memory");
@@ -494,17 +549,18 @@
         LAS float* scr = (LAS float*)(lds + wave * 16384);
         const int gw = vcu * 8 + wave, NGW = G * 8;
         constexpr int I_FI = 32 * 352, I_FO = 88 * 64, I_IN = 32 * 160, I_OUT = 32 * 64, I_LAYER = 2 * I_FI + 2 * I_FO + I_IN + I_OUT;
+        for (int rp = 0; rp < REP(8); ++rp)
         for (int it = gw; it < 2 * I_LAYER; it += NGW) {
             const int l = it / I_LAYER; int r = it % I_LAYER;
             if (r < 2 * I_FI) { const int s = r / I_FI; r -= s * I_FI;
-                transpose_item(a.in[I_WFI] + (size_t)(l * 2 + s) * DM * NFF2, DM, NFF2, (bf16*)(ws + WS_WFI) + (size_t)(l * 2 + s) * NFF2 * DM, scr, r, lane, true); continue; }
+                transpose_item(a.in[I_WFI] + (size_t)(l * 2 + s) * DM * NFF2, DM, NFF2, (bf16*)(ws + WS_WFI) + (size_t)(l * 2 + s) * NFF2 * DM, scr, r, lane, 1); continue; }
             r -= 2 * I_FI;
             if (r < 2 * I_FO) { const int s = r / I_FO; r -= s * I_FO;
-                transpose_item(a.in[I_WFO] + (size_t)(l * 2 + s) * DFF * DM, DFF, DM, (bf16*)(ws + WS_WFO) + (size_t)(l * 2 + s) * DM * DFF, scr, r, lane, false); continue; }
+                transpose_item(a.in[I_WFO] + (size_t)(l * 2 + s) * DFF * DM, DFF, DM, (bf16*)(ws + WS_WFO) + (size_t)(l * 2 + s) * DM * DFF, scr, r, lane, 0); continue; }
             r -= 2 * I_FO;
-            if (r < I_IN) { transpose_item(a.in[I_WIN] + (size_t)l * DM * INC, DM, INC, (bf16*)(ws + WS_WIN) + (size_t)l * INC * DM, scr, r, lane, false); continue; }
+            if (r < I_IN) { transpose_item(a.in[I_WIN] + (size_t)l * DM * INC, DM, INC, (bf16*)(ws + WS_WIN) + (size_t)l * INC * DM, scr, r, lane, 2); continue; }
             r -= I_IN;
-            transpose_item(a.in[I_WOUT] + (size_t)l * DM * DM, DM, DM, (bf16*)(ws + WS_WOUT) + (size_t)l * DM * DM, scr, r, lane, false);
+            transpose_item(a.in[I_WOUT] + (size_t)l * DM * DM, DM, DM, (bf16*)(ws + WS_WOUT) + (size_t)l * DM * DM, scr, r, lane, 0);
         }
     }
     __syncthreads();
@@ -550,6 +606,7 @@
         f32x4* X4 = (f32x4*)a.out; const f32x4* P4 = (const f32x4*)a.in[I_XP]; const f32x4* S4 = (const f32x4*)a.in[I_XS];
         constexpr int HALF4 = NCTX * DM / 4;
         for (int i = gt; i < HALF4; i += NGT) { X4[i] = P4[i]; X4[HALF4 + i] = S4[i]; }
+        if (gt < 2048) { const int l = gt >> 10, j = gt & 1023; float v = 0.f; if (l) { const float a0 = a.in[I_LB][j], a1 = a.in[I_LB][1024 + j]; v = 1.f / (1.f + expf(a0 - a1)); } ((float*)(ws + WS_LBV))[gt] = v; }
     }
 }
 
@@ -575,17 +632,6 @@
             const f32x4 h = v[j] * rstd * g * (sc + 1.0f) + sh;
             v2u w; w.x = pk2(h.x, h.y); w.y = pk2(h.z, h.w); o8[64 * j] = w; }
     }
-}
-
-__device__ __forceinline__ float lb_val(const Args& a, int l, int dir, int ch) {
-    if (l == 0) return 0.f;
-    const float a0 = a.in[I_LB][dir * 512 + ch], a1 = a.in[I_LB][1024 + dir * 512 + ch];
-    return 1.f / (1.f + expf(a0 - a1));
-}
-__device__ __forceinline__ void gate_fn(float z, float lb, float& k, float& lf) {
-    const float sg = 1.f / (1.f + expf(-z)), sn = 1.f / (1.f + expf(z));
-    const float f = lb + (1.f - lb) * sg;
-    lf = logf(fmaxf(f, 1e-30f)); k = (1.f - lb) * sn;
 }
 
 __device__ __forceinline__ void phase_prep(const Args& a, int l, int vcu, int G) {
@@ -620,42 +666,44 @@
 __device__ __forceinline__ void phase_hgrn_a(const Args& a, LAS unsigned char* lds, int l, int vcu, int G) {
     int tid_ = threadIdx.x; asm volatile("" : "+v"(tid_)); const int tid = tid_, lane = tid & 63, wave = tid >> 6, fr = lane & 15, fq = lane >> 4;
     const float* Z = (const float*)(a.ws + WS_Z);
-    float* US = (float*)(a.ws + WS_US); float* DEC = (float*)(a.ws + WS_DEC);
+    float* UT = (float*)(a.ws + WS_US); float* DEC = (float*)(a.ws + WS_DEC);
     LAS unsigned char* KT = lds;
     LAS unsigned char* VT = lds + 20480;
+    LAS float* TOT = (LAS float*)(lds + 30720);
+    const int d = tid & 127, h = (tid >> 7) & 1, dir = tid >> 8, pq = tid >> 7;
     for (int item = vcu; item < 2048; item += G) {
         const int gb = item >> 2, head = item & 3, row0 = gb * 32;
-        if (tid < 256) {
-            const int dir = tid >> 7, d = tid & 127;
-            const int zcol = (dir ? ZRB : ZRF) + head * 128 + d;
-            const float lb = lb_val(a, l, dir, head * 128 + d);
-            float kk[32], cum[32]; float run = 0.f;
-#pragma unroll
-            for (int i = 0; i < 32; ++i) { const int p = dir ? 31 - i : i; float k, lf; gate_fn(Z[(size_t)(row0 + p) * INC + zcol], lb, k, lf); run += lf; kk[i] = k; cum[i] = run; }
-#pragma unroll
-            for (int i = 0; i < 32; i += 2) { const float va = kk[i] * expf(run - cum[i]), vb = kk[i + 1] * expf(run - cum[i + 1]);
-                const int p = dir ? 30 - i : i;
-                *(LAS unsigned*)(KT + (dir * 128 + d) * 80 + p * 2) = pk2(dir ? vb : va, dir ? va : vb); }
-            DEC[((size_t)(dir * 512 + gb) * 4 + head) * 128 + d] = expf(run);
-        } else {
-            const int t2 = tid - 256, e = t2 & 127, ph = t2 >> 7;
-#pragma unroll
-            for (int i = 0; i < 16; i += 2) { const int p = ph * 16 + i;
-                const float v0 = Z[(size_t)(row0 + p) * INC + ZRI + head * 128 + e], v1 = Z[(size_t)(row0 + p + 1) * INC + ZRI + head * 128 + e];
-                *(LAS unsigned*)(VT + e * 80 + p * 2) = pk2(v0, v1); }
-        }
-        __syncthreads();
-#pragma unroll
-        for (int dir = 0; dir < 2; ++dir) {
-            const bf16x8 af = *(const LAS bf16x8*)(KT + (dir * 128 + wave * 16 + fr) * 80 + fq * 16);
-            float* Ub = US + ((size_t)(dir * 512 + gb) * 4 + head) * 16384;
-#pragma unroll
-            for (int et = 0; et < 8; ++et) {
-                const bf16x8 bfv = *(const LAS bf16x8*)(VT + (et * 16 + fr) * 80 + fq * 16);
+        const float* zk = Z + (size_t)row0 * INC + 2048 + dir * 512 + head * 128 + d;
+        float kk[16], c[16]; float run = 0.f;
+#pragma unroll
+        for (int j = 0; j < 16; ++j) { const int i = 16 * h + j, p = dir ? 31 - i : i; kk[j] = zk[(size_t)p * INC]; c[j] = zk[(size_t)p * INC + 2048]; }
+        float vv[8];
+#pragma unroll
+        for (int j = 0; j < 8; ++j) vv[j] = Z[(size_t)(row0 + 8 * pq + j) * INC + ZRI + head * 128 + d];
+#pragma unroll
+        for (int j = 0; j < 16; ++j) { run += c[j]; c[j] = run; }
+        TOT[(dir * 2 + h) * 128 + d] = run;
+        { v4u w; w.x = pk2(vv[0], vv[1]); w.y = pk2(vv[2], vv[3]); w.z = pk2(vv[4], vv[5]); w.w = pk2(vv[6], vv[7]); *(LAS v4u*)(VT + d * 80 + pq * 16) = w; }
+        __syncthreads();
+        const float other = TOT[(dir * 2 + (1 - h)) * 128 + d];
+        const float base = h ? run : run + other;
+#pragma unroll
+        for (int j = 0; j < 16; j += 2) { const float va = kk[j] * __expf(base - c[j]), vb = kk[j + 1] * __expf(base - c[j + 1]);
+            const int i = 16 * h + j, p = dir ? 30 - i : i;
+            *(LAS unsigned*)(KT + (dir * 128 + d) * 80 + p * 2) = pk2(dir ? vb : va, dir ? va : vb); }
+        if (h == 0) DEC[((size_t)(dir * 512 + gb) * 4 + head) * 128 + d] = __expf(run + other);
+        __syncthreads();
+        const bf16x8 af = *(const LAS bf16x8*)(VT + (wave * 16 + fr) * 80 + fq * 16);
+#pragma unroll
+        for (int dr = 0; dr < 2; ++dr) {
+            float* Ub = UT + ((size_t)(dr * 512 + gb) * 4 + head) * 16384;
+#pragma unroll
+            for (int dt = 0; dt < 8; ++dt) {
+                const bf16x8 bfv = *(const LAS bf16x8*)(KT + (dr * 128 + dt * 16 + fr) * 80 + fq * 16);
                 f32x4 acc = {0.f, 0.f, 0.f, 0.f};
                 acc = __builtin_amdgcn_mfma_f32_16x16x32_bf16(af, bfv, acc, 0, 0, 0);
 #pragma unroll
-                for (int i = 0; i < 4; ++i) Ub[(wave * 16 + 4 * fq + i) * 128 + et * 16 + fr] = acc[i];
+                for (int i = 0; i < 4; ++i) Ub[(wave * 16 + 4 * fq + i) * 128 + dt * 16 + fr] = acc[i];
             }
         }
         __syncthreads();
@@ -664,8 +712,9 @@
 
 __device__ __forceinline__ void phase_conv(const Args& a, LAS unsigned char* lds, int l, int vcu, int G) {
     int tid_ = threadIdx.x; asm volatile("" : "+v"(tid_)); const int tid = tid_, lane = tid & 63, wave = tid >> 6, ch = tid;
-    const float* Z = (const float*)(a.ws + WS_Z); bf16* MIX = (bf16*)(a.ws + WS_MIX);
-    LAS float* red = (LAS float*)lds;
+    const float* GL = (const float*)(a.ws + WS_GLU); bf16* MIX = (bf16*)(a.ws + WS_MIX);
+    LAS float* OB = (LAS float*)lds;
+    LAS float* STS = (LAS float*)(lds + 65536);
     float w[31];
 #pragma unroll
     for (int j = 0; j < 31; ++j) w[j] = a.in[I_CW][(size_t)(l * 31 + j) * 512 + ch];
@@ -675,24 +724,24 @@
         int s0, T; if (row0 < NCTX) { s0 = row0 & ~255; T = 256; } else { s0 = NCTX + ((row0 - NCTX) & ~4095); T = 4096; }
         float h[62];
 #pragma unroll
-        for (int i = 0; i < 62; ++i) { const int r = row0 - 15 + i; float v = 0.f;
-            if (r >= s0 && r < s0 + T) { const float ca = Z[(size_t)r * INC + ZCA + ch], cb = Z[(size_t)r * INC + ZCB + ch]; v = ca * sigm(cb); }
-            h[i] = v; }
+        for (int i = 0; i < 62; ++i) { const int r = row0 - 15 + i; h[i] = (r >= s0 && r < s0 + T) ? GL[(size_t)r * 512 + ch] : 0.f; }
         float o[32];
 #pragma unroll
         for (int p = 0; p < 32; ++p) { float acc = bias;
 #pragma unroll
             for (int j = 0; j < 31; ++j) acc += w[j] * h[p + j];
-            o[p] = acc; }
-#pragma unroll
-        for (int p = 0; p < 32; ++p) { const float s1 = wave_sum(o[p]), s2 = wave_sum(o[p] * o[p]); if (lane == 0) { red[(wave * 32 + p) * 2] = s1; red[(wave * 32 + p) * 2 + 1] = s2; } }
-        __syncthreads();
-#pragma unroll
-        for (int p = 0; p < 32; ++p) { float s1 = 0.f, s2 = 0.f;
-#pragma unroll
-            for (int wv = 0; wv < 8; ++wv) { s1 += red[(wv * 32 + p) * 2]; s2 += red[(wv * 32 + p) * 2 + 1]; }
+            o[p] = acc; OB[p * 512 + ch] = acc; }
+        __syncthreads();
+#pragma unroll
+        for (int t = 0; t < 4; ++t) { const int p = wave * 4 + t;
+            const f32x4 x0 = *(const LAS f32x4*)(OB + p * 512 + lane * 8), x1 = *(const LAS f32x4*)(OB + p * 512 + lane * 8 + 4);
+            const float s1 = wave_sum((x0.x + x0.y) + (x0.z + x0.w) + (x1.x + x1.y) + (x1.z + x1.w));
+            const float s2 = wave_sum((x0.x * x0.x + x0.y * x0.y) + (x0.z * x0.z + x0.w * x0.w) + (x1.x * x1.x + x1.y * x1.y) + (x1.z * x1.z + x1.w * x1.w));
             const float mu = s1 * (1.f / 512.f), var = fmaxf(s2 * (1.f / 512.f) - mu * mu, 0.f);
-            const float y = (o[p] - mu) * (1.0f / sqrtf(var + EPS)) * lg + lbb;
+            if (lane == 0) { STS[p * 2] = mu; STS[p * 2 + 1] = 1.0f / sqrtf(var + EPS); } }
+        __syncthreads();
+#pragma unroll
+        for (int p = 0; p < 32; ++p) { const float y = (o[p] - STS[p * 2]) * STS[p * 2 + 1] * lg + lbb;
             MIX[(size_t)(row0 + p) * DM + 1536 + ch] = f2bf(siluf(y)); }
         __syncthreads();
     }
@@ -716,102 +765,118 @@
     }
 }
 
-__device__ __forceinline__ void phase_hgrn_b(const Args& a, int l, int vcu, int G) {
+__device__ __forceinline__ void phase_hgrn_b(const Args& a, LAS unsigned char* lds, int l, int vcu, int G) {
     int tid_ = threadIdx.x; asm volatile("" : "+v"(tid_)); const int tid = tid_;
-    float* US = (float*)(a.ws + WS_US); const float* DEC = (const float*)(a.ws + WS_DEC);
+    const float* __restrict__ UT = (const float*)(a.ws + WS_US); const float* __restrict__ DEC = (const float*)(a.ws + WS_DEC);
+    bf16* __restrict__ ST = (bf16*)(a.ws + WS_ST16);
+    LAS float* TR = (LAS float*)lds;
     for (int item = vcu; item < 256; item += G) {
         const int b = item >> 3, head = (item >> 1) & 3, dir = item & 1;
-        f32x4 S[8];
-#pragma unroll
-        for (int j = 0; j < 8; ++j) S[j] = (f32x4){0.f, 0.f, 0.f, 0.f};
-        for (int i = 0; i < 8; ++i) { const int cc = dir ? 7 - i : i, gb = b * 8 + cc;
-            f32x4* U4 = (f32x4*)(US + ((size_t)(dir * 512 + gb) * 4 + head) * 16384); const float* dc = DEC + ((size_t)(dir * 512 + gb) * 4 + head) * 128;
-#pragma unroll
-            for (int j = 0; j < 8; ++j) { const int i4 = tid + 512 * j; const f32x4 u = U4[i4]; const float dd = dc[i4 >> 5]; U4[i4] = S[j]; S[j] = S[j] * dd + u; } }
-        f32x4* O4 = (f32x4*)(a.out + OUT_ST + ((((size_t)b * 2 + l) * 2 + dir) * 4 + head) * 16384);
-#pragma unroll
-        for (int j = 0; j < 8; ++j) O4[tid + 512 * j] = S[j];
+        f32x4 S[4][2];
+#pragma unroll
+        for (int j = 0; j < 4; ++j) { S[j][0] = (f32x4){0.f, 0.f, 0.f, 0.f}; S[j][1] = (f32x4){0.f, 0.f, 0.f, 0.f}; }
+#pragma unroll 2
+        for (int i = 0; i < 8; ++i) { const int cc = dir ? 7 - i : i, gb = b * 8 + cc; const size_t cb = ((size_t)(dir * 512 + gb) * 4 + head);
+            const float* U = UT + cb * 16384; const float* dc = DEC + cb * 128; bf16* So = ST + cb * 16384;
+#pragma unroll
+            for (int j = 0; j < 4; ++j) { const int flat = 8 * (tid + 512 * j), d0 = flat & 127;
+                const f32x4 u0 = *(const f32x4*)(U + flat), u1 = *(const f32x4*)(U + flat + 4), e0 = *(const f32x4*)(dc + d0), e1 = *(const f32x4*)(dc + d0 + 4);
+                v4u w; w.x = pk2(S[j][0].x, S[j][0].y); w.y = pk2(S[j][0].z, S[j][0].w); w.z = pk2(S[j][1].x, S[j][1].y); w.w = pk2(S[j][1].z, S[j][1].w);
+                *(v4u*)(So + flat) = w;
+                S[j][0] = S[j][0] * e0 + u0; S[j][1] = S[j][1] * e1 + u1; } }
+        __syncthreads();
+#pragma unroll
+        for (int j = 0; j < 4; ++j) { const int flat = 8 * (tid + 512 * j), e = flat >> 7, d0 = flat & 127;
+#pragma unroll
+            for (int k = 0; k < 4; ++k) { TR[e * 129 + d0 + k] = S[j][0][k]; TR[e * 129 + d0 + 4 + k] = S[j][1][k]; } }
+        __syncthreads();
+        float* O = a.out + OUT_ST + ((((size_t)b * 2 + l) * 2 + dir) * 4 + head) * 16384;
+#pragma unroll
+        for (int j = 0; j < 8; ++j) { const int idx = tid + 512 * j, dd = idx >> 5, e4 = (idx & 31) * 4;
+            f32x4 v; v.x = TR[e4 * 129 + dd]; v.y = TR[(e4 + 1) * 129 + dd]; v.z = TR[(e4 + 2) * 129 + dd]; v.w = TR[(e4 + 3) * 129 + dd];
+            *(f32x4*)(O + dd * 128 + e4) = v; }
+        __syncthreads();
     }
     for (int item = vcu; item < 256; item += G) {
         const int combo = item >> 4, part = item & 15, b2 = combo >> 3, dir = (combo >> 2) & 1, head = combo & 3;
-        const int flat = part * 1024 + tid * 2, d = flat >> 7;
-        f32x2 S = *(const f32x2*)(a.in[I_ST] + ((((size_t)b2 * 2 + l) * 2 + dir) * 4 + head) * 16384 + flat);
+        const int flat = part * 1024 + tid * 2, e = flat >> 7, d0 = flat & 127;
+        const float* Sin = a.in[I_ST] + ((((size_t)b2 * 2 + l) * 2 + dir) * 4 + head) * 16384;
+        f32x2 S; S.x = Sin[d0 * 128 + e]; S.y = Sin[(d0 + 1) * 128 + e];
         const int gb0 = 256 + b2 * 128;
-#pragma unroll 8
-        for (int i = 0; i < 128; ++i) { const int cc = dir ? 127 - i : i, gb = gb0 + cc;
-            f32x2* U2 = (f32x2*)(US + ((size_t)(dir * 512 + gb) * 4 + head) * 16384 + flat);
-            const float dd = DEC[((size_t)(dir * 512 + gb) * 4 + head) * 128 + d];
-            const f32x2 u = *U2; *U2 = S; S = S * dd + u; }
+#pragma unroll 16
+        for (int i = 0; i < 128; ++i) { const int cc = dir ? 127 - i : i, gb = gb0 + cc; const size_t cb = ((size_t)(dir * 512 + gb) * 4 + head);
+            const f32x2 u = *(const f32x2*)(UT + cb * 16384 + flat), dd = *(const f32x2*)(DEC + cb * 128 + d0);
+            *(unsigned*)(ST + cb * 16384 + flat) = pk2(S.x, S.y);
+            S = S * dd + u; }
     }
 }
 
 __device__ __forceinline__ void phase_hgrn_c(const Args& a, LAS unsigned char* lds, int l, int vcu, int G) {
     int tid_ = threadIdx.x; asm volatile("" : "+v"(tid_)); const int tid = tid_, lane = tid & 63, wave = tid >> 6, fr = lane & 15, fq = lane >> 4;
-    const float* Z = (const float*)(a.ws + WS_Z); const float* US = (const float*)(a.ws + WS_US); bf16* MIX = (bf16*)(a.ws + WS_MIX);
+    const float* Z = (const float*)(a.ws + WS_Z); const bf16* ST = (const bf16*)(a.ws + WS_ST16); bf16* MIX = (bf16*)(a.ws + WS_MIX);
     constexpr int QP = 272;
-    constexpr int O_QX = 0, O_KX = 17408, O_VT = 34816, O_ST = 45056, O_AM = 110592, O_ER = 115712, O_RED = 116736;
+    constexpr int O_QX = 0, O_KX = 17408, O_QI = 34816, O_VT = 52224, O_AM = 62464, O_TOT = 67584, O_RED = 69632;
     LAS unsigned char* QX = lds + O_QX;
     LAS unsigned char* KX = lds + O_KX;
+    LAS unsigned char* QI = lds + O_QI;
     LAS unsigned char* VT = lds + O_VT;
-    LAS unsigned char* ST = lds + O_ST;
     LAS unsigned char* AM = lds + O_AM;
-    LAS float* ER = (LAS float*)(lds + O_ER);
+    LAS float* TOT = (LAS float*)(lds + O_TOT);
     LAS float* RED = (LAS float*)(lds + O_RED);
+    const int d = tid & 127, h = (tid >> 7) & 1, dir = tid >> 8, pq = tid >> 7;
     for (int item = vcu; item < 2048; item += G) {
         const int gb = item >> 2, head = item & 3, row0 = gb * 32;
-        if (tid < 256) {
-            const int dir = tid >> 7, d = tid & 127;
-            const int zcol = (dir ? ZRB : ZRF) + head * 128 + d;
-            const float lb = lb_val(a, l, dir, head * 128 + d);
-            float kk[32], cum[32]; float run = 0.f;
-#pragma unroll
-            for (int i = 0; i < 32; ++i) { const int p = dir ? 31 - i : i; float k, lf; gate_fn(Z[(size_t)(row0 + p) * INC + zcol], lb, k, lf); run += lf; kk[i] = k; cum[i] = run; }
-            const float ref = cum[15];
-#pragma unroll
-            for (int i = 0; i < 32; ++i) { const int p = dir ? 31 - i : i; const float q = Z[(size_t)(row0 + p) * INC + ZRQ + head * 128 + d];
-                *(LAS bf16*)(QX + (dir * 32 + p) * QP + d * 2) = f2bf(q * expf(cum[i] - ref));
-                *(LAS bf16*)(KX + (dir * 32 + p) * QP + d * 2) = f2bf(kk[i] * expf(ref - cum[i])); }
-            ER[dir * 128 + d] = expf(ref);
-        } else {
-            const int t2 = tid - 256, e = t2 & 127, ph = t2 >> 7;
-#pragma unroll
-            for (int i = 0; i < 16; i += 2) { const int p = ph * 16 + i;
-                const float v0 = Z[(size_t)(row0 + p) * INC + ZRI + head * 128 + e], v1 = Z[(size_t)(row0 + p + 1) * INC + ZRI + head * 128 + e];
-                *(LAS unsigned*)(VT + e * 80 + p * 2) = pk2(v0, v1); }
-        }
-        __syncthreads();
-#pragma unroll
-        for (int dir = 0; dir < 2; ++dir) {
-            const float* Sg = US + ((size_t)(dir * 512 + gb) * 4 + head) * 16384;
-#pragma unroll 4
-            for (int it = 0; it < 16; ++it) { const int pi = wave * 16 + it, eb = pi & 7, c = pi >> 3, e = eb * 16 + fr, d0 = 8 * c + 2 * fq;
-                const float s0 = Sg[d0 * 128 + e] * ER[dir * 128 + d0], s1 = Sg[(d0 + 1) * 128 + e] * ER[dir * 128 + d0 + 1];
-                *(LAS unsigned*)(ST + dir * 32768 + e * 256 + ((c ^ (e & 15)) * 16) + fq * 4) = pk2(s0, s1); }
-        }
+        bf16x8 sB[2][4];
+#pragma unroll
+        for (int dr = 0; dr < 2; ++dr)
+#pragma unroll
+            for (int kt = 0; kt < 4; ++kt) sB[dr][kt] = *(const bf16x8*)(ST + ((size_t)(dr * 512 + gb) * 4 + head) * 16384 + (wave * 16 + fr) * 128 + (4 * kt + fq) * 8);
+        const float* zk = Z + (size_t)row0 * INC + 2048 + dir * 512 + head * 128 + d;
+        const float* zq = Z + (size_t)row0 * INC + ZRQ + head * 128 + d;
+        float kk[16], c[16], qq[16]; float run = 0.f;
+#pragma unroll
+        for (int j = 0; j < 16; ++j) { const int i = 16 * h + j, p = dir ? 31 - i : i; kk[j] = zk[(size_t)p * INC]; c[j] = zk[(size_t)p * INC + 2048]; qq[j] = zq[(size_t)p * INC]; }
+        float vv[8];
+#pragma unroll
+        for (int j = 0; j < 8; ++j) vv[j] = Z[(size_t)(row0 + 8 * pq + j) * INC + ZRI + head * 128 + d];
+#pragma unroll
+        for (int j = 0; j < 16; ++j) { run += c[j]; c[j] = run; }
+        TOT[(dir * 2 + h) * 128 + d] = run;
+        { v4u w; w.x = pk2(vv[0], vv[1]); w.y = pk2(vv[2], vv[3]); w.z = pk2(vv[4], vv[5]); w.w = pk2(vv[6], vv[7]); *(LAS v4u*)(VT + d * 80 + pq * 16) = w; }
+        __syncthreads();
+        const float other = TOT[(dir * 2 + (1 - h)) * 128 + d];
+        const float xo = h ? 0.f : -run;
+        const float io = h ? other : 0.f;
+#pragma unroll
+        for (int j = 0; j < 16; ++j) { const int i = 16 * h + j, p = dir ? 31 - i : i; const int off = (dir * 32 + p) * QP + d * 2;
+            const float ex = __expf(c[j] + xo);
+            *(LAS bf16*)(QX + off) = f2bf(qq[j] * ex);
+            *(LAS bf16*)(KX + off) = f2bf(kk[j] * __builtin_amdgcn_rcpf(ex));
+            *(LAS bf16*)(QI + off) = f2bf(qq[j] * __expf(c[j] + io)); }
+        __syncthreads();
         {
-            const int dir = wave >> 2, mt = (wave >> 1) & 1, nt = wave & 1;
+            const int dr = wave >> 2, mt = (wave >> 1) & 1, nt = wave & 1;
             f32x4 acc = {0.f, 0.f, 0.f, 0.f};
 #pragma unroll
             for (int kt = 0; kt < 4; ++kt) {
-                const bf16x8 af = *(const LAS bf16x8*)(QX + (dir * 32 + mt * 16 + fr) * QP + kt * 64 + fq * 16);
-                const bf16x8 bfv = *(const LAS bf16x8*)(KX + (dir * 32 + nt * 16 + fr) * QP + kt * 64 + fq * 16);
+                const bf16x8 af = *(const LAS bf16x8*)(QX + (dr * 32 + mt * 16 + fr) * QP + kt * 64 + fq * 16);
+                const bf16x8 bfv = *(const LAS bf16x8*)(KX + (dr * 32 + nt * 16 + fr) * QP + kt * 64 + fq * 16);
                 acc = __builtin_amdgcn_mfma_f32_16x16x32_bf16(af, bfv, acc, 0, 0, 0); }
 #pragma unroll
-            for (int i = 0; i < 4; ++i) { const int p = mt * 16 + 4 * fq + i, pp = nt * 16 + fr; const bool keep = dir ? (pp >= p) : (pp <= p);
-                *(LAS bf16*)(AM + (dir * 32 + p) * 80 + pp * 2) = f2bf(keep ? acc[i] : 0.f); }
+            for (int i = 0; i < 4; ++i) { const int p = mt * 16 + 4 * fq + i, pp = nt * 16 + fr; const bool keep = dr ? (pp >= p) : (pp <= p);
+                *(LAS bf16*)(AM + (dr * 32 + p) * 80 + pp * 2) = f2bf(keep ? acc[i] : 0.f); }
         }
         __syncthreads();
         f32x4 o[2];
 #pragma unroll
         for (int mt = 0; mt < 2; ++mt) { o[mt] = (f32x4){0.f, 0.f, 0.f, 0.f};
 #pragma unroll
-            for (int dir = 0; dir < 2; ++dir) {
+            for (int dr = 0; dr < 2; ++dr) {
 #pragma unroll
                 for (int kt = 0; kt < 4; ++kt) {
-                    const bf16x8 af = *(const LAS bf16x8*)(QX + (dir * 32 + mt * 16 + fr) * QP + kt * 64 + fq * 16);
-                    const bf16x8 bfv = *(const LAS bf16x8*)(ST + dir * 32768 + (wave * 16 + fr) * 256 + (((4 * kt + fq) ^ fr) * 16));
-                    o[mt] = __builtin_amdgcn_mfma_f32_16x16x32_bf16(af, bfv, o[mt], 0, 0, 0); }
-                const bf16x8 af = *(const LAS bf16x8*)(AM + (dir * 32 + mt * 16 + fr) * 80 + fq * 16);
+                    const bf16x8 af = *(const LAS bf16x8*)(QI + (dr * 32 + mt * 16 + fr) * QP + kt * 64 + fq * 16);
+                    o[mt] = __builtin_amdgcn_mfma_f32_16x16x32_bf16(af, sB[dr][kt], o[mt], 0, 0, 0); }
+                const bf16x8 af = *(const LAS bf16x8*)(AM + (dr * 32 + mt * 16 + fr) * 80 + fq * 16);
                 const bf16x8 bfv = *(const LAS bf16x8*)(VT + (wave * 16 + fr) * 80 + fq * 16);
                 o[mt] = __builtin_amdgcn_mfma_f32_16x16x32_bf16(af, bfv, o[mt], 0, 0, 0);
             } }
@@ -836,6 +901,7 @@
 }
 
 constexpr int N_PHASES = 25;
+
 enum { K_ALL = 0, K_P0, K_NORM, K_FFI, K_FFO, K_WIN, K_MIXA, K_MIXB, K_MIXC, K_WOUT };
 template <int KIND>
 __global__ void __launch_bounds__(512, 2) mega_fwd(Args args) {
@@ -860,11 +926,11 @@
     for (int l = 0; l < 2; ++l) {
         const int pb = 1 + 12 * l;
         const float* bada = args.in[I_BADA] + (size_t)l * MODW;
-        if (HAS(K_NORM) && IN(pb + 0)) { phase_norm(args, l, 0, vcu, G); SEAM(pb + 0); }
+        if (HAS(K_NORM) && IN(pb + 0)) { for (int rp = 0; rp < REP(1); ++rp) phase_norm(args, l, 0, vcu, G); SEAM(pb + 0); }
         if (HAS(K_FFI) && IN(pb + 1)) {
             pg8::Gemm g{(const bf16*)(ws + WS_H), (const bf16*)(ws + WS_WFI) + (size_t)(l * 2 + 0) * NFF2 * DM, NTOK, NFF2, DM}; pg8::StaticOrder S; S.init(NTOK, NFF2, G, bx);
             pg8::EpiSwiGLU E{(bf16*)(ws + WS_Z), DFF};
-            pg8::gemm_phase<pg8::EpiSwiGLU, pg8::StaticOrder, true, true>(lds, g, S, E);
+            for (int rp = 0; rp < REP(7); ++rp) pg8::gemm_phase<pg8::EpiSwiGLU, pg8::StaticOrder, true, true>(lds, g, S, E);
             SEAM(pb + 1);
         }
         if (HAS(K_FFO) && IN(pb + 2)) {
@@ -873,44 +939,44 @@
             pg8::gemm_phase<pg8::EpiResid, pg8::StaticOrder, true, true>(lds, g, S, E);
             SEAM(pb + 2);
         }
-        if (HAS(K_NORM) && IN(pb + 3)) { phase_norm(args, l, 1, vcu, G); SEAM(pb + 3); }
+        if (HAS(K_NORM) && IN(pb + 3)) { for (int rp = 0; rp < REP(1); ++rp) phase_norm(args, l, 1, vcu, G); SEAM(pb + 3); }
         if (HAS(K_WIN) && IN(pb + 4)) {
             pg8::Gemm g{(const bf16*)(ws + WS_H), (const bf16*)(ws + WS_WIN) + (size_t)l * INC * DM, NTOK, INC, DM}; pg8::StaticOrder S; S.init(NTOK, INC, G, bx);
-            pg8::EpiF32 E{(float*)(ws + WS_Z), INC};
-            pg8::gemm_phase<pg8::EpiF32, pg8::StaticOrder, true, true>(lds, g, S, E);
+            pg8::EpiWin E{(float*)(ws + WS_Z), (const float*)(ws + WS_LBV) + l * 1024, (float*)(ws + WS_GLU)};
+            pg8::gemm_phase<pg8::EpiWin, pg8::StaticOrder, true, true>(lds, g, S, E);
             SEAM(pb + 4);
         }
         if (HAS(K_MIXA) && IN(pb + 5)) {
 #ifndef NO_PREP
-            phase_prep(args, l, vcu, G);
+            for (int rp = 0; rp < REP(2); ++rp) phase_prep(args, l, vcu, G);
 #endif
 #ifndef NO_HGRNA
-            phase_hgrn_a(args, lds, l, vcu, G);
+            for (int rp = 0; rp < REP(3); ++rp) phase_hgrn_a(args, lds, l, vcu, G);
 #endif
 #ifndef NO_CONV
-            phase_conv(args, lds, l, vcu, G);
+            for (int rp = 0; rp < REP(4); ++rp) phase_conv(args, lds, l, vcu, G);
 #endif
             SEAM(pb + 5); }
         if (HAS(K_MIXB) && IN(pb + 6)) {
 #ifndef NO_ATTN
-            phase_attn(args, lds_raw, l, vcu, G);
+            for (int rp = 0; rp < REP(5); ++rp) phase_attn(args, lds_raw, l, vcu, G);
 #endif
 #ifndef NO_HGRNB
-            phase_hgrn_b(args, l, vcu, G);
+            phase_hgrn_b(args, lds, l, vcu, G);
 #endif
             SEAM(pb + 6); }
-        if (HAS(K_MIXC) && IN(pb + 7)) { phase_hgrn_c(args, lds, l, vcu, G); SEAM(pb + 7); }
+        if (HAS(K_MIXC) && IN(pb + 7)) { for (int rp = 0; rp < REP(6); ++rp) phase_hgrn_c(args, lds, l, vcu, G); SEAM(pb + 7); }
         if (HAS(K_WOUT) && IN(pb + 8)) {
             pg8::Gemm g{(const bf16*)(ws + WS_MIX), (const bf16*)(ws + WS_WOUT) + (size_t)l * DM * DM, NTOK, DM, DM}; pg8::StaticOrder S; S.init(NTOK, DM, G, bx);
             pg8::EpiResid E{X, mod + (size_t)l * MODW + 5 * DM, bada + 5 * DM, 1.0f};
             pg8::gemm_phase<pg8::EpiResid, pg8::StaticOrder, true, true>(lds, g, S, E);
             SEAM(pb + 8);
         }
-        if (HAS(K_NORM) && IN(pb + 9)) { phase_norm(args, l, 2, vcu, G); SEAM(pb + 9); }
+        if (HAS(K_NORM) && IN(pb + 9)) { for (int rp = 0; rp < REP(1); ++rp) phase_norm(args, l, 2, vcu, G); SEAM(pb + 9); }
         if (HAS(K_FFI) && IN(pb + 10)) {
             pg8::Gemm g{(const bf16*)(ws + WS_H), (const bf16*)(ws + WS_WFI) + (size_t)(l * 2 + 1) * NFF2 * DM, NTOK, NFF2, DM}; pg8::StaticOrder S; S.init(NTOK, NFF2, G, bx);
             pg8::EpiSwiGLU E{(bf16*)(ws + WS_Z), DFF};
-            pg8::gemm_phase<pg8::EpiSwiGLU, pg8::StaticOrder, true, true>(lds, g, S, E);
+            for (int rp = 0; rp < REP(7); ++rp) pg8::gemm_phase<pg8::EpiSwiGLU, pg8::StaticOrder, true, true>(lds, g, S, E);
             SEAM(pb + 10);
         }
         if (HAS(K_FFO) && IN(pb + 11)) {
```
